# Optimization experiments

Measured on AMD Instinct MI355X. Metric: run time of the kernel, lower is better.

Reference implementation:

```python
"""One inference step of a 1-layer hybrid decoder trunk (Hymba-style parallel head groups).

Layer (post-norm, DeepNorm residual scaling, macaron channel mixing):
  x <- LN1(ALPHA*x + 0.5*SwiGLU_1(x))
  x <- LN2(ALPHA*x + W_out [ RG-LRU group (x) || DSA sparse-attention group (x) ])
  x <- LN3(ALPHA*x + 0.5*SwiGLU_2(x))
One combined input projection w_in whose columns are partitioned as
  [rnn_x | rnn_gate | q | k | v | q_idx | k_idx | w_idx]; one output projection w_out.

Inputs:
  x_prompt (BATCH, SEQ, D_MODEL), x_sample (DEC_BATCH, DEC_SEQ, D_MODEL)
  cache_k, cache_v   (DEPTH, N_POOL, PAGE_SIZE, N_KV_HEADS, HEAD_DIM)  paged attention K/V
  cache_k_idx        (DEPTH, N_POOL, PAGE_SIZE, IDX_DIM)               paged indexer keys
  state_conv         (DEPTH, DEC_BATCH, CONV_W-1, D_RNN)                last conv input rows
  state_rnn          (DEPTH, DEC_BATCH, D_RNN)                          RG-LRU hidden state
  page_table         (DEC_BATCH, N_PAGES) int32, N_PAGES = PAST_LEN // PAGE_SIZE
  then per-layer weights (leading DEPTH axis).
Output tuple:
  (y_prompt (BATCH, SEQ, D_MODEL), y_sample (DEC_BATCH, DEC_SEQ, D_MODEL),
   k_prompt (DEPTH, BATCH, SEQ, N_KV_HEADS, HEAD_DIM), v_prompt (same),
   k_idx_prompt (DEPTH, BATCH, SEQ, IDX_DIM), conv_prompt (DEPTH, BATCH, CONV_W-1, D_RNN),
   rnn_prompt (DEPTH, BATCH, D_RNN),
   k_sample (DEPTH, DEC_BATCH, DEC_SEQ, N_KV_HEADS, HEAD_DIM), v_sample (same),
   k_idx_sample (DEPTH, DEC_BATCH, DEC_SEQ, IDX_DIM), conv_sample (DEPTH, DEC_BATCH, CONV_W-1, D_RNN),
   rnn_sample (DEPTH, DEC_BATCH, D_RNN))
"""
import functools
import jax, jax.numpy as jnp
from jax import lax
import numpy as np

D_MODEL = 2048
BATCH = 2
SEQ = 4096
DEPTH = 1
DEC_BATCH = 32
DEC_SEQ = 4
PAST_LEN = 8192
PAGE_SIZE = 128

D_MIX = D_MODEL
D_RNN = D_MIX // 2
LRU_BLOCKS = 8
LRU_BW = D_RNN // LRU_BLOCKS
CONV_W = 4
LRU_C = 8.0
HEAD_DIM = 128
N_Q_HEADS = (D_MIX - D_RNN) // HEAD_DIM
N_KV_HEADS = 4
GQA_GROUP = N_Q_HEADS // N_KV_HEADS
IDX_HEADS = 8
IDX_DIM = 64
TOPK_MAX = 256
Q_BLOCK = 128
D_FF = 5504
LN_EPS = 1e-5
ALPHA = (2.0 * DEPTH) ** 0.25
BETA = (8.0 * DEPTH) ** -0.25
ATTN_SCALE = HEAD_DIM ** -0.5
IDX_SCALE = IDX_DIM ** -0.5
IDX_W_SCALE = IDX_HEADS ** -0.5
SPLIT_SIZES = (D_RNN, D_RNN, N_Q_HEADS * HEAD_DIM, N_KV_HEADS * HEAD_DIM,
               N_KV_HEADS * HEAD_DIM, IDX_HEADS * IDX_DIM, IDX_DIM, IDX_HEADS)
D_IN = sum(SPLIT_SIZES)
SPLIT_POINTS = tuple(int(s) for s in np.cumsum(SPLIT_SIZES)[:-1])


def layer_norm(x, g, b):
    xf = x.astype(jnp.float32)
    mu = jnp.mean(xf, axis=-1, keepdims=True)
    var = jnp.mean(jnp.square(xf - mu), axis=-1, keepdims=True)
    return ((xf - mu) * lax.rsqrt(var + LN_EPS) * g + b).astype(x.dtype)


def swiglu(x, w_gu, w_down):
    gate, up = jnp.split(x @ w_gu, 2, axis=-1)
    return (jax.nn.silu(gate) * up) @ w_down


def causal_conv(x, buf, w, b):
    T = x.shape[1]
    xp = jnp.concatenate([buf.astype(x.dtype), x], axis=1)
    out = b + w[0] * xp[:, 0:T]
    for j in range(1, CONV_W):
        out = out + w[j] * xp[:, j:j + T]
    return out, xp[:, -(CONV_W - 1):]


def rg_lru(xc, h0, w_a, b_a, w_i, b_i, lam):
    B, T, _ = xc.shape
    xb = xc.reshape(B, T, LRU_BLOCKS, LRU_BW)
    r = jax.nn.sigmoid((jnp.einsum('btnc,ncd->btnd', xb, w_a).reshape(B, T, D_RNN) + b_a).astype(jnp.float32))
    i = jax.nn.sigmoid((jnp.einsum('btnc,ncd->btnd', xb, w_i).reshape(B, T, D_RNN) + b_i).astype(jnp.float32))
    log_a = -LRU_C * r * jax.nn.softplus(-lam.astype(jnp.float32))
    a = jnp.exp(log_a)
    u = jnp.sqrt(-jnp.expm1(2.0 * log_a)) * i * xc.astype(jnp.float32)
    u = u.at[:, 0].add(a[:, 0] * h0.astype(jnp.float32))

    def combine(left, right):
        return (left[0] * right[0], right[0] * left[1] + right[1])

    _, h = lax.associative_scan(combine, (a, u), axis=1)
    return h, h[:, -1]


def indexer_scores(qi, wi, ki):
    s = jax.nn.relu(jnp.einsum('bqhd,bld->bqhl', qi, ki).astype(jnp.float32) * IDX_SCALE)
    return jnp.einsum('bqhl,bqh->bql', s, wi.astype(jnp.float32) * IDX_W_SCALE)


def attend_selected(q, kg, vg, valid):
    B, Q = q.shape[:2]
    qg = q.reshape(B, Q, N_KV_HEADS, GQA_GROUP, HEAD_DIM)
    logits = jnp.einsum('bqngd,bqsnd->bqngs', qg, kg).astype(jnp.float32) * ATTN_SCALE
    logits = jnp.where(valid[:, :, None, None, :], logits, -jnp.inf)
    p = jax.nn.softmax(logits, axis=-1).astype(vg.dtype)
    o = jnp.einsum('bqngs,bqsnd->bqngd', p, vg)
    return o.reshape(B, Q, N_Q_HEADS * HEAD_DIM)


def select_and_attend(q, scores, admissible, t_pos, topk, gather):
    scores = jnp.where(admissible[None], scores, -jnp.inf)
    _, idx = lax.top_k(scores, topk)
    valid = idx <= t_pos[None, :, None]
    kg, vg = gather(idx)
    return attend_selected(q, kg, vg, valid)


def prompt_sparse_attention(q, k, v, qi, ki, wi):
    B, S = q.shape[:2]
    topk = min(TOPK_MAX, S // 4)
    n_blk = S // Q_BLOCK
    key_pos = jnp.arange(S)

    def to_blocks(a):
        return jnp.moveaxis(a.reshape((B, n_blk, Q_BLOCK) + a.shape[2:]), 1, 0)

    def gather(idx):
        take = jax.vmap(lambda rows, ii: rows[ii])
        return take(k, idx), take(v, idx)

    def one_block(args):
        qb, qib, wib, blk = args
        t = blk * Q_BLOCK + jnp.arange(Q_BLOCK)
        scores = indexer_scores(qib, wib, ki)
        admissible = key_pos[None, :] <= t[:, None]
        return select_and_attend(qb, scores, admissible, t, topk, gather)

    out = lax.map(one_block, (to_blocks(q), to_blocks(qi), to_blocks(wi), jnp.arange(n_blk)))
    return jnp.moveaxis(out, 0, 1).reshape(B, S, N_Q_HEADS * HEAD_DIM)


def sample_sparse_attention(q, k, v, qi, ki, wi, cache_k, cache_v, cache_k_idx, page_table):
    B, T = q.shape[:2]
    n_past = page_table.shape[1] * PAGE_SIZE
    L = n_past + T
    topk = min(TOPK_MAX, L // 4)
    past_ki = cache_k_idx[page_table].reshape(B, n_past, IDX_DIM)
    keys_idx = jnp.concatenate([past_ki, ki.astype(past_ki.dtype)], axis=1)
    t = n_past + jnp.arange(T)
    scores = indexer_scores(qi, wi, keys_idx)
    admissible = jnp.arange(L)[None, :] <= t[:, None]

    def gather(idx):
        in_past = idx < n_past
        pidx = jnp.minimum(idx, n_past - 1)
        phys = jax.vmap(lambda pt, ii: pt[ii])(page_table, pidx // PAGE_SIZE)
        off = pidx % PAGE_SIZE
        nidx = jnp.clip(idx - n_past, 0, T - 1)
        take = jax.vmap(lambda rows, ii: rows[ii])

        def pick(pool, new):
            past_rows = pool[phys, off]
            new_rows = take(new, nidx).astype(past_rows.dtype)
            return jnp.where(in_past[..., None, None], past_rows, new_rows)

        return pick(cache_k, k), pick(cache_v, v)

    return select_and_attend(q, scores, admissible, t, topk, gather)


def decoder_layer(x, attn_fn, conv_buf, h0, ln1_g, ln1_b, ffn1_w_gu, ffn1_w_down, w_in,
                  conv_w, conv_b, lru_w_a, lru_b_a, lru_w_i, lru_b_i, lru_lambda, w_out,
                  ln2_g, ln2_b, ffn2_w_gu, ffn2_w_down, ln3_g, ln3_b):
    B, T, _ = x.shape
    x = layer_norm(ALPHA * x + 0.5 * swiglu(x, ffn1_w_gu, ffn1_w_down), ln1_g, ln1_b)
    xr, gr, q, k, v, qi, ki, wi = jnp.split(x @ w_in, SPLIT_POINTS, axis=-1)
    xc, conv_state = causal_conv(xr, conv_buf, conv_w, conv_b)
    h, h_last = rg_lru(xc, h0, lru_w_a, lru_b_a, lru_w_i, lru_b_i, lru_lambda)
    rnn_out = h.astype(x.dtype) * jax.nn.gelu(gr)
    q = q.reshape(B, T, N_Q_HEADS, HEAD_DIM)
    k = k.reshape(B, T, N_KV_HEADS, HEAD_DIM)
    v = v.reshape(B, T, N_KV_HEADS, HEAD_DIM)
    qi = qi.reshape(B, T, IDX_HEADS, IDX_DIM)
    attn_out = attn_fn(q, k, v, qi, ki, wi)
    mix = jnp.concatenate([rnn_out, attn_out.astype(x.dtype)], axis=-1) @ w_out
    x = layer_norm(ALPHA * x + mix, ln2_g, ln2_b)
    x = layer_norm(ALPHA * x + 0.5 * swiglu(x, ffn2_w_gu, ffn2_w_down), ln3_g, ln3_b)
    return x, k, v, ki, conv_state, h_last


def setup_inputs(seed: int = 0) -> dict:
    key = jax.random.key(seed)
    ks = jax.random.split(key, 32)
    n_pages = PAST_LEN // PAGE_SIZE
    n_used = DEC_BATCH * n_pages
    n_pool = n_used + n_used // 4

    def nrm(k, shape, scale):
        return jax.random.normal(k, shape, jnp.float32) * scale

    u = jax.random.uniform(ks[19], (DEPTH, D_RNN), jnp.float32, minval=0.9, maxval=0.999)
    s = u ** (1.0 / LRU_C)
    return {
        'x_prompt': nrm(ks[0], (BATCH, SEQ, D_MODEL), 1.0),
        'x_sample': nrm(ks[1], (DEC_BATCH, DEC_SEQ, D_MODEL), 1.0),
        'cache_k': nrm(ks[2], (DEPTH, n_pool, PAGE_SIZE, N_KV_HEADS, HEAD_DIM), 1.0),
        'cache_v': nrm(ks[3], (DEPTH, n_pool, PAGE_SIZE, N_KV_HEADS, HEAD_DIM), 1.0),
        'cache_k_idx': nrm(ks[4], (DEPTH, n_pool, PAGE_SIZE, IDX_DIM), 1.0),
        'state_conv': nrm(ks[5], (DEPTH, DEC_BATCH, CONV_W - 1, D_RNN), 1.0),
        'state_rnn': nrm(ks[6], (DEPTH, DEC_BATCH, D_RNN), 0.5),
        'page_table': jax.random.permutation(ks[7], n_pool)[:n_used].reshape(DEC_BATCH, n_pages).astype(jnp.int32),
        'ln1_g': 1.0 + nrm(ks[8], (DEPTH, D_MODEL), 0.01),
        'ln1_b': nrm(ks[9], (DEPTH, D_MODEL), 0.01),
        'ffn1_w_gu': nrm(ks[10], (DEPTH, D_MODEL, 2 * D_FF), D_MODEL ** -0.5),
        'ffn1_w_down': nrm(ks[11], (DEPTH, D_FF, D_MODEL), BETA * D_FF ** -0.5),
        'w_in': nrm(ks[12], (DEPTH, D_MODEL, D_IN), D_MODEL ** -0.5),
        'conv_w': nrm(ks[13], (DEPTH, CONV_W, D_RNN), CONV_W ** -0.5),
        'conv_b': nrm(ks[14], (DEPTH, D_RNN), 0.01),
        'lru_w_a': nrm(ks[15], (DEPTH, LRU_BLOCKS, LRU_BW, LRU_BW), LRU_BW ** -0.5),
        'lru_b_a': nrm(ks[16], (DEPTH, D_RNN), 0.01),
        'lru_w_i': nrm(ks[17], (DEPTH, LRU_BLOCKS, LRU_BW, LRU_BW), LRU_BW ** -0.5),
        'lru_b_i': nrm(ks[18], (DEPTH, D_RNN), 0.01),
        'lru_lambda': jnp.log(s) - jnp.log1p(-s),
        'w_out': nrm(ks[20], (DEPTH, D_MIX, D_MODEL), BETA * D_MIX ** -0.5),
        'ln2_g': 1.0 + nrm(ks[21], (DEPTH, D_MODEL), 0.01),
        'ln2_b': nrm(ks[22], (DEPTH, D_MODEL), 0.01),
        'ffn2_w_gu': nrm(ks[23], (DEPTH, D_MODEL, 2 * D_FF), D_MODEL ** -0.5),
        'ffn2_w_down': nrm(ks[24], (DEPTH, D_FF, D_MODEL), BETA * D_FF ** -0.5),
        'ln3_g': 1.0 + nrm(ks[25], (DEPTH, D_MODEL), 0.01),
        'ln3_b': nrm(ks[26], (DEPTH, D_MODEL), 0.01),
    }


def reference(x_prompt, x_sample, cache_k, cache_v, cache_k_idx, state_conv, state_rnn, page_table,
              ln1_g, ln1_b, ffn1_w_gu, ffn1_w_down, w_in, conv_w, conv_b, lru_w_a, lru_b_a,
              lru_w_i, lru_b_i, lru_lambda, w_out, ln2_g, ln2_b, ffn2_w_gu, ffn2_w_down, ln3_g, ln3_b):
    B = x_prompt.shape[0]
    y_p, y_s = x_prompt, x_sample
    kp_l, vp_l, kip_l, cp_l, hp_l = [], [], [], [], []
    ks_l, vs_l, kis_l, cs_l, hs_l = [], [], [], [], []
    for l in range(DEPTH):
        lw = dict(ln1_g=ln1_g[l], ln1_b=ln1_b[l], ffn1_w_gu=ffn1_w_gu[l], ffn1_w_down=ffn1_w_down[l],
                  w_in=w_in[l], conv_w=conv_w[l], conv_b=conv_b[l], lru_w_a=lru_w_a[l],
                  lru_b_a=lru_b_a[l], lru_w_i=lru_w_i[l], lru_b_i=lru_b_i[l],
                  lru_lambda=lru_lambda[l], w_out=w_out[l], ln2_g=ln2_g[l], ln2_b=ln2_b[l],
                  ffn2_w_gu=ffn2_w_gu[l], ffn2_w_down=ffn2_w_down[l], ln3_g=ln3_g[l], ln3_b=ln3_b[l])
        y_p, kp, vp, kip, cp, hp = decoder_layer(
            y_p, prompt_sparse_attention,
            jnp.zeros((B, CONV_W - 1, D_RNN), y_p.dtype), jnp.zeros((B, D_RNN), jnp.float32), **lw)
        sample_attn = functools.partial(sample_sparse_attention, cache_k=cache_k[l], cache_v=cache_v[l],
                                        cache_k_idx=cache_k_idx[l], page_table=page_table)
        y_s, ksm, vsm, kism, csm, hsm = decoder_layer(y_s, sample_attn, state_conv[l], state_rnn[l], **lw)
        kp_l.append(kp); vp_l.append(vp); kip_l.append(kip); cp_l.append(cp); hp_l.append(hp)
        ks_l.append(ksm); vs_l.append(vsm); kis_l.append(kism); cs_l.append(csm); hs_l.append(hsm)
    return (y_p, y_s,
            jnp.stack(kp_l), jnp.stack(vp_l), jnp.stack(kip_l), jnp.stack(cp_l), jnp.stack(hp_l),
            jnp.stack(ks_l), jnp.stack(vs_l), jnp.stack(kis_l), jnp.stack(cs_l), jnp.stack(hs_l))
```

## Files before the change

### kernel.hip

```cpp
#include <hip/hip_runtime.h>
#include <stdint.h>

namespace pg8 {
#define PG8_LAS __attribute__((address_space(3)))
typedef unsigned short bf16_t;
typedef short bf16x8 __attribute__((ext_vector_type(8)));
typedef float f32x4 __attribute__((ext_vector_type(4)));
typedef unsigned u32x4 __attribute__((ext_vector_type(4)));
constexpr int BM = 256, BK = 64, HALF = 128, HTB = HALF * BK * 2  , STAGE_BYTES = 8 * HTB, NXCD = 8, WGM = 8;

__host__ __device__ __forceinline__ int lds_byte(int r, int c) { const int st = (r >> 4) * 2 + (c >> 5), rr = r & 15, cc = c & 31, ob = rr * 64 + cc * 2; return st * 1024 + (ob ^ (((ob >> 9) & 1) << 5)); }
__host__ __device__ __forceinline__ void stage_rc(int b, int& R, int& C) { const int st = b / 1024, sb = b % 1024, swz = sb ^ (((sb >> 9) & 1) << 5); R = (st >> 1) * 16 + swz / 64; C = (st & 1) * 32 + (swz % 64) / 2; }
__host__ __device__ __forceinline__ int perm32(int rho) { const int n = rho >> 4, i = rho & 15; return 8 * (i >> 2) + 4 * n + (i & 3); }

struct Unit { int pm, pn, k0, nt, aux; };
struct Gemm { const bf16_t* A; const bf16_t* Bt; int M, N, K; };

struct StaticOrder {
    int nM, nN, nwg, G, c, ntk;
    __host__ __device__ __forceinline__ void init(int M, int N, int G_, int c_, int K_ = 0) { nM = M / BM; nN = N / BM; nwg = nM * nN; G = G_; c = c_; ntk = K_ / BK; }
    __host__ __device__ __forceinline__ bool next(int i, Unit& u) const {
        const long L = (long)i * G + c; if (L >= nwg) return false;
        int wgid = (int)L; { const int q = nwg / NXCD, r = nwg % NXCD, xcd = wgid % NXCD, off = wgid / NXCD; wgid = (xcd < r ? xcd * (q + 1) : r * (q + 1) + (xcd - r) * q) + off; }
        const int nig = WGM * nN, gid = wgid / nig, fm = gid * WGM, gsz = (nM - fm) < WGM ? (nM - fm) : WGM;
        u.pm = fm + ((wgid % nig) % gsz); u.pn = (wgid % nig) / gsz; u.k0 = 0; u.nt = ntk; u.aux = -1; return true;
    }
    __device__ __forceinline__ void a_ready(const Unit&) const {}
    __device__ __forceinline__ void done(const Unit&) const {}
};

__device__ __forceinline__ unsigned cvt_pk_bf16(float lo, float hi) { unsigned r; asm volatile("v_cvt_pk_bf16_f32 %0, %1, %2" : "=v"(r) : "v"(lo), "v"(hi)); return r; }
typedef float f32x2 __attribute__((ext_vector_type(2)));

template <class Epi, class Sched, bool ALIGN_EPI = false, bool SP2 = false>
__device__ __forceinline__ void gemm_phase(PG8_LAS unsigned char* lds, const Gemm g, const Sched& S, const Epi& E) {
    int tid_v = threadIdx.x; asm volatile("" : "+v"(tid_v));
    const int tid = tid_v, wid = __builtin_amdgcn_readfirstlane(tid >> 6), lane = tid & 63, wr = wid >> 2, wc = wid & 3, fr = lane & 15, fq = lane >> 4;
    const int K = g.K;
    unsigned voffA[2], voffB[2];
#pragma unroll
    for (int i = 0; i < 2; ++i) { int R, C; stage_rc(tid * 16 + i * 8192, R, C); const int Rb = Epi::PERM ? ((R & ~31) + perm32(R & 31)) : R;
        voffA[i] = (unsigned)(R * K + C) * 2u; voffB[i] = (unsigned)(Rb * K + C) * 2u; }
    const size_t kstep = (size_t)(BK * 2);
    const size_t hstep = (size_t)HALF * K * 2;
    const size_t tstep = 2 * hstep;
    const unsigned ldsw = (unsigned)wid * 1024u;
    const int aoff = lds_byte(wr * 64 + fr, fq * 8), boff = lds_byte(wc * 32 + fr, fq * 8);
#define PG8_SA(b, h) (((b) * 2 + (h)) * HTB)
#define PG8_SB(b, h) ((4 + (b) * 2 + (h)) * HTB)
#define PG8_STAGE(bufoff, gbase, voff) do { _Pragma("unroll") for (int _i = 0; _i < 2; ++_i) \
        __builtin_amdgcn_global_load_lds((const unsigned*)((const char*)(gbase) + (voff)[_i]), (PG8_LAS unsigned*)(lds + (bufoff) + ldsw + _i * 8192), 16, 0, 0); } while (0)
#define PG8_LDA(dst, b, h) do { _Pragma("unroll") for (int m = 0; m < 4; ++m) _Pragma("unroll") for (int k = 0; k < 2; ++k) dst[m][k] = *(const PG8_LAS bf16x8*)(lds + PG8_SA(b, h) + aoff + m * 2048 + k * 1024); } while (0)
#define PG8_LDB(dst, b, h) do { _Pragma("unroll") for (int n = 0; n < 2; ++n) _Pragma("unroll") for (int k = 0; k < 2; ++k) dst[n][k] = *(const PG8_LAS bf16x8*)(lds + PG8_SB(b, h) + boff + n * 2048 + k * 1024); } while (0)
#define PG8_MMA(ai, bj, At, Bt) do { __builtin_amdgcn_s_setprio(1); _Pragma("unroll") for (int m = 0; m < 4; ++m) _Pragma("unroll") for (int n = 0; n < 2; ++n) _Pragma("unroll") for (int k = 0; k < 2; ++k) \
        acc[ai][bj][m][n] = __builtin_amdgcn_mfma_f32_16x16x32_bf16(Bt[n][k], At[m][k], acc[ai][bj][m][n], 0, 0, 0); __builtin_amdgcn_s_setprio(0); } while (0)
#define PG8_WAIT_V(n) asm volatile("s_waitcnt vmcnt(" #n ")" ::: "memory")
#define PG8_WAIT_L(n) asm volatile("s_waitcnt lgkmcnt(" #n ")" ::: "memory")
#define PG8_BAR __builtin_amdgcn_s_barrier()
#define PG8_SCHED __builtin_amdgcn_sched_barrier(0)
    Unit cur, nxt; int ui = 0;
    if (!S.next(0, cur)) return;
    f32x4 acc[2][2][4][2];
#pragma unroll
    for (int a = 0; a < 2; ++a)
#pragma unroll
        for (int b = 0; b < 2; ++b)
#pragma unroll
            for (int m = 0; m < 4; ++m)
#pragma unroll
                for (int n = 0; n < 2; ++n) acc[a][b][m][n] = (f32x4){0.f, 0.f, 0.f, 0.f};
    bf16x8 At[4][2], B0[2][2], B1[2][2];
    const char* cA = (const char*)g.A + (size_t)cur.pm * tstep + (size_t)cur.k0 * 2; const char* cB = (const char*)g.Bt + (size_t)cur.pn * tstep + (size_t)cur.k0 * 2;
    S.a_ready(cur);
    if constexpr (SP2) {
        PG8_STAGE(PG8_SB(0, 0), cB, voffB); PG8_STAGE(PG8_SB(0, 1), cB + hstep, voffB); PG8_STAGE(PG8_SA(0, 0), cA, voffA); PG8_STAGE(PG8_SA(0, 1), cA + hstep, voffA);
        if (wr == 1) PG8_BAR;
        PG8_WAIT_V(2); PG8_BAR;
        PG8_STAGE(PG8_SB(1, 0), cB + kstep, voffB); PG8_STAGE(PG8_SA(1, 0), cA + kstep, voffA); PG8_STAGE(PG8_SB(1, 1), cB + hstep + kstep, voffB);
        PG8_WAIT_V(6); PG8_BAR;
    } else {
        PG8_STAGE(PG8_SB(0, 0), cB, voffB); PG8_STAGE(PG8_SA(0, 0), cA, voffA); PG8_STAGE(PG8_SB(0, 1), cB + hstep, voffB); PG8_STAGE(PG8_SA(0, 1), cA + hstep, voffA);
        if (wr == 1) PG8_BAR;
        PG8_WAIT_V(4); PG8_BAR;
        PG8_STAGE(PG8_SB(1, 0), cB + kstep, voffB); PG8_STAGE(PG8_SA(1, 0), cA + kstep, voffA); PG8_STAGE(PG8_SB(1, 1), cB + hstep + kstep, voffB);
        PG8_WAIT_V(6); PG8_BAR;
    }
    for (;;) {
        const bool has_next = S.next(ui + 1, nxt);
        const char* nA = has_next ? (const char*)g.A + (size_t)nxt.pm * tstep + (size_t)nxt.k0 * 2 : cA; const char* nB = has_next ? (const char*)g.Bt + (size_t)nxt.pn * tstep + (size_t)nxt.k0 * 2 : cB;
        const int nt = cur.nt;
        for (int t = 0; t < nt; t += 2) {
            const bool last = (t == nt - 2);
            const char* a1 = cA + (size_t)(t + 1) * kstep;
            const char* a2 = last ? nA : cA + (size_t)(t + 2) * kstep; const char* b2 = last ? nB : cB + (size_t)(t + 2) * kstep;
            const char* a3 = a2 + kstep; const char* b3 = b2 + kstep;
            if (last && has_next) S.a_ready(nxt);
            if constexpr (SP2) {
            PG8_LDB(B0, 0, 0); PG8_LDB(B1, 0, 1); PG8_SCHED; PG8_LDA(At, 0, 0); PG8_STAGE(PG8_SA(1, 1), a1 + hstep, voffA);
            PG8_WAIT_V(8); PG8_WAIT_L(0); PG8_BAR; PG8_MMA(0, 0, At, B0); PG8_MMA(0, 1, At, B1); PG8_BAR; PG8_SCHED;
            PG8_LDA(At, 0, 1); PG8_STAGE(PG8_SB(0, 0), b2, voffB); PG8_STAGE(PG8_SB(0, 1), b2 + hstep, voffB); PG8_STAGE(PG8_SA(0, 0), a2, voffA);
            PG8_WAIT_V(8); PG8_WAIT_L(0); PG8_BAR; PG8_MMA(1, 0, At, B0); PG8_MMA(1, 1, At, B1); PG8_BAR; PG8_SCHED;
            PG8_LDB(B0, 1, 0); PG8_LDB(B1, 1, 1); PG8_SCHED; PG8_LDA(At, 1, 0); PG8_STAGE(PG8_SA(0, 1), a2 + hstep, voffA);
            PG8_WAIT_V(8); PG8_WAIT_L(0); PG8_BAR; PG8_MMA(0, 0, At, B0); PG8_MMA(0, 1, At, B1); PG8_BAR; PG8_SCHED;
            PG8_LDA(At, 1, 1); PG8_STAGE(PG8_SB(1, 0), b3, voffB); PG8_STAGE(PG8_SB(1, 1), b3 + hstep, voffB); PG8_STAGE(PG8_SA(1, 0), a3, voffA);
            PG8_WAIT_V(8); PG8_WAIT_L(0); PG8_BAR; PG8_MMA(1, 0, At, B0); PG8_MMA(1, 1, At, B1); PG8_BAR; PG8_SCHED;
            } else {
            PG8_LDB(B0, 0, 0); PG8_SCHED; PG8_LDA(At, 0, 0); PG8_STAGE(PG8_SA(1, 1), a1 + hstep, voffA);
            PG8_WAIT_L(8); PG8_BAR; PG8_WAIT_L(0); PG8_MMA(0, 0, At, B0); PG8_BAR; PG8_SCHED;
            PG8_LDB(B1, 0, 1); PG8_STAGE(PG8_SB(0, 0), b2, voffB);
            PG8_BAR; PG8_WAIT_L(0); PG8_MMA(0, 1, At, B1); PG8_BAR;
            PG8_LDA(At, 0, 1); PG8_STAGE(PG8_SA(0, 0), a2, voffA);
            PG8_BAR; PG8_WAIT_L(0); PG8_MMA(1, 0, At, B0); PG8_BAR; PG8_SCHED;
            PG8_STAGE(PG8_SB(0, 1), b2 + hstep, voffB);
            PG8_WAIT_V(6); PG8_BAR; PG8_MMA(1, 1, At, B1); PG8_BAR;
            PG8_LDB(B0, 1, 0); PG8_SCHED; PG8_LDA(At, 1, 0); PG8_STAGE(PG8_SA(0, 1), a2 + hstep, voffA);
            PG8_WAIT_L(8); PG8_BAR; PG8_WAIT_L(0); PG8_MMA(0, 0, At, B0); PG8_BAR; PG8_SCHED;
            PG8_LDB(B1, 1, 1); PG8_STAGE(PG8_SB(1, 0), b3, voffB);
            PG8_BAR; PG8_WAIT_L(0); PG8_MMA(0, 1, At, B1); PG8_BAR;
            PG8_LDA(At, 1, 1); PG8_STAGE(PG8_SA(1, 0), a3, voffA);
            PG8_BAR; PG8_WAIT_L(0); PG8_MMA(1, 0, At, B0); PG8_BAR; PG8_SCHED;
            PG8_STAGE(PG8_SB(1, 1), b3 + hstep, voffB);
            PG8_WAIT_V(6); PG8_BAR; PG8_MMA(1, 1, At, B1); PG8_BAR;
            }
        }
        if constexpr (ALIGN_EPI) { if (wr == 0) PG8_BAR; }
        if constexpr (!Epi::AFTER_DRAIN) { E(acc, cur, wr, wc, fr, fq); S.done(cur); }
        if (!has_next) break;
#pragma unroll
        for (int a = 0; a < 2; ++a)
#pragma unroll
            for (int b = 0; b < 2; ++b)
#pragma unroll
                for (int m = 0; m < 4; ++m)
#pragma unroll
                    for (int n = 0; n < 2; ++n) acc[a][b][m][n] = (f32x4){0.f, 0.f, 0.f, 0.f};
        cur = nxt; cA = nA; cB = nB; ++ui;
        if constexpr (ALIGN_EPI) { if (wr == 1) PG8_BAR; }
    }
    PG8_WAIT_V(0);
    if constexpr (!ALIGN_EPI) { if (wr == 0) PG8_BAR; }
    PG8_BAR;
    if constexpr (Epi::AFTER_DRAIN) { E.fused(acc, cur, wr, wc, fr, fq, lds, wid, lane); S.done(cur); }
#undef PG8_SA
#undef PG8_SB
#undef PG8_STAGE
#undef PG8_LDA
#undef PG8_LDB
#undef PG8_MMA
#undef PG8_WAIT_V
#undef PG8_WAIT_L
#undef PG8_BAR
#undef PG8_SCHED
}

}

#define XB_TMO      128
#define XB_XCNT(j)  (256  + 64 * (j))
#define XB_XSUB(j)  (1280 + 64 * (j))
#define XB_XGEN(j)  (2304 + 64 * (j))
#define XB_TOP      3328
#define XB_TOPGEN   3392
#define XCD_BAR_WORDS 3456
#define XB_SPIN_CAP (1u << 18)
#define LAS __attribute__((address_space(3)))

__device__ __forceinline__ unsigned xb_ld(unsigned* p)              { return __hip_atomic_load(p, __ATOMIC_RELAXED, __HIP_MEMORY_SCOPE_AGENT); }
__device__ __forceinline__ unsigned xb_add(unsigned* p, unsigned v) { return __hip_atomic_fetch_add(p, v, __ATOMIC_RELAXED, __HIP_MEMORY_SCOPE_AGENT); }
__device__ __forceinline__ unsigned xb_xcc_id() { return (unsigned)__builtin_amdgcn_s_getreg((3 << 11) | 20) & 0xFu; }
#define XB_SPIN(cond, bar) do { unsigned _sp = 0; while (cond) { __builtin_amdgcn_s_sleep(1); \
    if ((++_sp & 255u) == 0u) { if (xb_ld(&(bar)[XB_TMO])) break; if (_sp > XB_SPIN_CAP) { atomicAdd(&(bar)[XB_TMO], 1u); break; } } } } while (0)

struct XcdBarrier {
    unsigned* bar; unsigned x;
    volatile LAS unsigned* st;
};

__device__ __forceinline__ XcdBarrier xcd_barrier_post(unsigned* bar, volatile LAS unsigned* st) {
    XcdBarrier b; b.bar = bar; b.x = xb_xcc_id(); b.st = st;
    if (threadIdx.x == 0) (void)xb_add(&bar[XB_XCNT(b.x)], 1u);
    return b;
}
__device__ __forceinline__ void xcd_barrier_complete(unsigned* bar, unsigned x, unsigned& nloc, unsigned& nx) {
    const unsigned G = gridDim.x * gridDim.y * gridDim.z;
    unsigned sum, cnt, mine, sp = 0u;
    for (;;) {
        sum = 0u; cnt = 0u; mine = 0u;
#pragma unroll
        for (unsigned j = 0; j < 16; ++j) { const unsigned c = xb_ld(&bar[XB_XCNT(j)]); sum += c; cnt += (c > 0u) ? 1u : 0u; mine = (j == x) ? c : mine; }
        if (sum == G) break;
        __builtin_amdgcn_s_sleep(1);
        if ((++sp & 255u) == 0u) { if (xb_ld(&bar[XB_TMO])) break; if (sp > XB_SPIN_CAP) { atomicAdd(&bar[XB_TMO], 1u); break; } }
    }
    nloc = mine > 0u ? mine : 1u; nx = cnt > 0u ? cnt : 1u;
}

__device__ __forceinline__ void xcd_barrier(const XcdBarrier& b) {
    asm volatile("s_waitcnt vmcnt(0)" ::: "memory");
    __syncthreads();
    if (threadIdx.x == 0) {
        unsigned* bar = b.bar;
        __builtin_amdgcn_s_waitcnt(0);
        unsigned nloc = b.st[0], nx = b.st[1];
        if (nloc == 0u) { xcd_barrier_complete(bar, b.x, nloc, nx); b.st[0] = nloc; b.st[1] = nx; }
        const unsigned old = xb_add(&bar[XB_XSUB(b.x)], 1u);
        const unsigned gen = old / nloc;
        if (old + 1u == (gen + 1u) * nloc) {
            __builtin_amdgcn_fence(__ATOMIC_RELEASE, "agent");
            asm volatile("s_waitcnt vmcnt(0)" ::: "memory");
            const unsigned og = xb_add(&bar[XB_TOP], 1u);
            const unsigned tg = og / nx;
            if (og + 1u == (tg + 1u) * nx) xb_add(&bar[XB_TOPGEN], 1u);
            else XB_SPIN(xb_ld(&bar[XB_TOPGEN]) == tg, bar);
            __builtin_amdgcn_fence(__ATOMIC_ACQUIRE, "agent");
            xb_add(&bar[XB_XGEN(b.x)], 1u);
            asm volatile("s_waitcnt vmcnt(0)" ::: "memory");
        } else {
            XB_SPIN(xb_ld(&bar[XB_XGEN(b.x)]) == gen, bar);
            __builtin_amdgcn_fence(__ATOMIC_ACQUIRE, "agent");
            asm volatile("s_waitcnt vmcnt(0)" ::: "memory");
        }
    }
    __syncthreads();
}


namespace {
typedef unsigned short bf16_t;
typedef float f32x4 __attribute__((ext_vector_type(4)));
typedef unsigned u32x4 __attribute__((ext_vector_type(4)));
typedef unsigned u32x2 __attribute__((ext_vector_type(2)));

constexpr int D = 2048, SEQ = 4096, NB = 2, MP = NB * SEQ, DB = 32, DS = 4, MS = DB * DS, MT = MP + MS, MPAD = 8448;
constexpr int DFF = 5504, DRNN = 1024, HD = 128, NKV = 4, IDH = 8, IDD = 64, DIN = 4680, DINP = 4864;
constexpr int NPAGES = 64, PAGE = 128, NPAST = NPAGES * PAGE, LS = NPAST + DS, TOPK = 256;
constexpr int C_XR = 0, C_GR = 1024, C_Q = 2048, C_K = 3072, C_V = 3584, C_QI = 4096, C_KI = 4608, C_WI = 4672;
constexpr float ALPHA = 1.189207115002721f, LN_EPS = 1e-5f, ATTN_SCALE = 0.08838834764831845f, IDX_SCALE = 0.125f, IDX_W_SCALE = 0.35355339059327373f;
constexpr size_t O_YP = 0, O_YS = 16777216, O_KP = 17039360, O_VP = 21233664, O_KIP = 25427968, O_CP = 25952256, O_HP = 25958400,
                 O_KS = 25960448, O_VS = 26025984, O_KIS = 26091520, O_CS = 26099712, O_HS = 26198016;
constexpr int SCS_LD = 8256;
constexpr int ZLD = DINP;

constexpr size_t al256(size_t x) { return (x + 255) & ~(size_t)255; }
constexpr size_t WS_CTL = 0;
constexpr size_t CTL_BYTES = 65536;
constexpr size_t WS_WGU1 = WS_CTL + CTL_BYTES;
constexpr size_t WS_WD1 = WS_WGU1 + al256((size_t)2 * DFF * D * 2);
constexpr size_t WS_WIN = WS_WD1 + al256((size_t)D * DFF * 2);
constexpr size_t WS_WOUT = WS_WIN + al256((size_t)DINP * D * 2);
constexpr size_t WS_WGU2 = WS_WOUT + al256((size_t)D * D * 2);
constexpr size_t WS_WD2 = WS_WGU2 + al256((size_t)2 * DFF * D * 2);
constexpr size_t WS_XB = WS_WD2 + al256((size_t)D * DFF * 2);
constexpr size_t WS_H = WS_XB + al256((size_t)MPAD * D * 2);
constexpr size_t WS_T = WS_H + al256((size_t)MPAD * DFF * 2);
constexpr size_t WS_X1 = WS_T + al256((size_t)MPAD * D * 4);
constexpr size_t WS_X2 = WS_X1 + al256((size_t)MPAD * D * 4);
constexpr size_t WS_XR = WS_X2 + al256((size_t)MPAD * D * 4);
constexpr size_t WS_GG = WS_XR + al256((size_t)MPAD * DRNN * 4);
constexpr size_t WS_QI = WS_GG + al256((size_t)MPAD * DRNN * 4);
constexpr size_t WS_WI = WS_QI + al256((size_t)MPAD * 512 * 4);
constexpr size_t WS_KIH = WS_WI + al256((size_t)MPAD * 8 * 4);
constexpr size_t WS_KIL = WS_KIH + al256((size_t)MPAD * 64 * 2);
constexpr size_t WS_ZEND = WS_KIL + al256((size_t)MPAD * 64 * 2);
constexpr size_t WS_CATB = WS_ZEND;
constexpr size_t WS_HL = WS_CATB + al256((size_t)MPAD * D * 2);
constexpr size_t WS_PP = WS_HL + al256((size_t)MT * DRNN * 4);
constexpr size_t WS_GI = WS_PP + al256((size_t)MT * DRNN * 4);
constexpr size_t WS_SCP = WS_GI + al256((size_t)MT * DRNN * 4);
constexpr size_t WS_SCS = WS_SCP + al256((size_t)MP * SEQ * 4);
constexpr size_t WS_SEL = WS_SCS + al256((size_t)MS * SCS_LD * 4);
constexpr size_t WS_NSEL = WS_SEL + al256((size_t)MT * TOPK * 4);
constexpr size_t WS_SUMA = WS_NSEL + al256((size_t)MT * 4);
constexpr size_t WS_SUMH = WS_SUMA + al256((size_t)130 * DRNN * 4);
constexpr size_t WS_WAT = WS_SUMH + al256((size_t)130 * DRNN * 4);
constexpr size_t WS_WIT = WS_WAT + al256((size_t)8 * 128 * 128 * 2);
constexpr size_t WS_BM = WS_WIT + al256((size_t)8 * 128 * 128 * 2);
constexpr size_t WS_QB = WS_BM + al256((size_t)MP * 64 * 8);
constexpr size_t WS_KB = WS_QB + al256((size_t)MPAD * 1024 * 2);
constexpr size_t WS_VB = WS_KB + al256((size_t)MPAD * 512 * 2);
constexpr size_t WS_END = WS_VB + al256((size_t)MPAD * 512 * 2);
constexpr size_t WS_PS = WS_END;
constexpr size_t WS_END2 = WS_PS + al256((size_t)21 * MS * D * 4);
constexpr size_t WS_CTR = WS_CTL + 32768;

constexpr int NWAVES = 8, NTHREADS = 512;
#ifndef MID_DUP
#define MID_DUP 0
#endif
#ifndef REP_G
#define REP_G 1
#endif
#ifndef REP_T
#define REP_T 1
#endif
#ifndef REP_5
#define REP_5 2
#endif
constexpr int LDS_STAGE = 131072, LDS_MISC = 134144, LDS_BYTES = 135168;

struct Params {
    const float* in[27];
    float* out;
    unsigned char* ws;
    int ph_lo, ph_hi, li, pad_;
};

__device__ __forceinline__ unsigned cvt_pk_bf16(float lo, float hi) { unsigned r; asm volatile("v_cvt_pk_bf16_f32 %0, %1, %2" : "=v"(r) : "v"(lo), "v"(hi)); return r; }
__device__ __forceinline__ int fresh_tid() { int t = threadIdx.x; asm volatile("" : "+v"(t)); return t; }
__device__ __forceinline__ float sigmoidf_(float x) { return 1.0f / (1.0f + expf(-x)); }
__device__ __forceinline__ float gelu_tanh(float x) { return 0.5f * x * (1.0f + tanhf(0.7978845608028654f * (x + 0.044715f * x * x * x))); }
__device__ __forceinline__ bf16_t f2bf(float f) { return (bf16_t)(cvt_pk_bf16(f, 0.f) & 0xffffu); }

struct EpiSwiGLU {
    static constexpr bool PERM = true, AFTER_DRAIN = false;
    bf16_t* H;
    __device__ __forceinline__ void operator()(const f32x4 (&acc)[2][2][4][2], const pg8::Unit& u, int wr, int wc, int fr, int fq) const {
        const int row0 = u.pm * 256 + wr * 64 + fr, col0 = u.pn * 128 + wc * 32 + 8 * fq;
#pragma unroll
        for (int ai = 0; ai < 2; ++ai)
#pragma unroll
            for (int m = 0; m < 4; ++m) {
                bf16_t* rowp = H + (size_t)(row0 + ai * 128 + m * 16) * DFF + col0;
                float h[8];
#pragma unroll
                for (int n = 0; n < 2; ++n)
#pragma unroll
                    for (int j = 0; j < 4; ++j) {
                        const float g = acc[ai][0][m][n][j], up = acc[ai][1][m][n][j];
                        const float sg = __builtin_amdgcn_rcpf(1.0f + __builtin_amdgcn_exp2f(-1.4426950408889634f * g));
                        h[n * 4 + j] = g * sg * up;
                    }
                u32x4 w; w.x = cvt_pk_bf16(h[0], h[1]); w.y = cvt_pk_bf16(h[2], h[3]); w.z = cvt_pk_bf16(h[4], h[5]); w.w = cvt_pk_bf16(h[6], h[7]);
                *(u32x4*)rowp = w;
            }
    }
};
struct EpiResid {
    static constexpr bool PERM = false, AFTER_DRAIN = false;
    const float* Xp; const float* Xs; float* T; float s;
    __device__ __forceinline__ void operator()(const f32x4 (&acc)[2][2][4][2], const pg8::Unit& u, int wr, int wc, int fr, int fq) const {
        const int row0 = u.pm * 256 + wr * 64 + fr, col0 = u.pn * 256 + wc * 32 + 4 * fq;
#pragma unroll
        for (int ai = 0; ai < 2; ++ai)
#pragma unroll
            for (int m = 0; m < 4; ++m) {
                const int row = row0 + ai * 128 + m * 16;
                if (row < MT) {
                    const float* xr = (row < MP) ? Xp + (size_t)row * D + col0 : Xs + (size_t)(row - MP) * D + col0;
                    float* tr = T + (size_t)row * D + col0;
#pragma unroll
                    for (int bj = 0; bj < 2; ++bj)
#pragma unroll
                        for (int n = 0; n < 2; ++n) { const f32x4 xv = *(const f32x4*)(xr + bj * 128 + n * 16); *(f32x4*)(tr + bj * 128 + n * 16) = xv * ALPHA + acc[ai][bj][m][n] * s; }
                }
            }
    }
};
struct EpiF32 {
    static constexpr bool PERM = false, AFTER_DRAIN = false;
    float* C; int ldc;
    __device__ __forceinline__ void operator()(const f32x4 (&acc)[2][2][4][2], const pg8::Unit& u, int wr, int wc, int fr, int fq) const {
        const int row0 = u.pm * 256 + wr * 64 + fr, col0 = u.pn * 256 + wc * 32 + 4 * fq;
#pragma unroll
        for (int ai = 0; ai < 2; ++ai)
#pragma unroll
            for (int m = 0; m < 4; ++m) {
                float* rowp = C + (size_t)(row0 + ai * 128 + m * 16) * ldc + col0;
#pragma unroll
                for (int bj = 0; bj < 2; ++bj)
#pragma unroll
                    for (int n = 0; n < 2; ++n) *(f32x4*)(rowp + bj * 128 + n * 16) = acc[ai][bj][m][n];
            }
    }
};


struct EpiWin {
    static constexpr bool PERM = false, AFTER_DRAIN = false;
    float* XR; float* GG; bf16_t* QB; bf16_t* KB; bf16_t* VB; float* QI; bf16_t* KIH; bf16_t* KIL; float* WI; float* out;
    template <class F> __device__ __forceinline__ void each(const f32x4 (&acc)[2][2][4][2], const pg8::Unit& u, int wr, int wc, int fr, int fq, F f) const {
        const int row0 = u.pm * 256 + wr * 64 + fr, cl = wc * 32 + 4 * fq;
#pragma unroll
        for (int ai = 0; ai < 2; ++ai)
#pragma unroll
            for (int m = 0; m < 4; ++m)
#pragma unroll
                for (int bj = 0; bj < 2; ++bj)
#pragma unroll
                    for (int n = 0; n < 2; ++n) f(row0 + ai * 128 + m * 16, cl + 128 * bj + 16 * n, acc[ai][bj][m][n]);
    }
    static __device__ __forceinline__ u32x2 pk4(const f32x4 v) { u32x2 w; w.x = cvt_pk_bf16(v[0], v[1]); w.y = cvt_pk_bf16(v[2], v[3]); return w; }
    __device__ __forceinline__ void operator()(const f32x4 (&acc)[2][2][4][2], const pg8::Unit& u, int wr, int wc, int fr, int fq) const {
        const int pn = u.pn;
        if (pn < 4) each(acc, u, wr, wc, fr, fq, [&](int row, int c, const f32x4 v) { *(f32x4*)(XR + (size_t)row * DRNN + pn * 256 + c) = v; });
        else if (pn < 8) each(acc, u, wr, wc, fr, fq, [&](int row, int c, const f32x4 v) { *(f32x4*)(GG + (size_t)row * DRNN + (pn - 4) * 256 + c) = (f32x4){gelu_tanh(v[0]), gelu_tanh(v[1]), gelu_tanh(v[2]), gelu_tanh(v[3])}; });
        else if (pn < 12) each(acc, u, wr, wc, fr, fq, [&](int row, int c, const f32x4 v) { *(u32x2*)(QB + (size_t)row * 1024 + (pn - 8) * 256 + c) = pk4(v); });
        else if (pn < 16) {
            bf16_t* B = (pn < 14) ? KB : VB; const size_t op = (pn < 14) ? O_KP : O_VP, os = (pn < 14) ? O_KS : O_VS; const int c0 = (pn & 1) * 256;
            each(acc, u, wr, wc, fr, fq, [&](int row, int c, const f32x4 v) {
                *(u32x2*)(B + (size_t)row * 512 + c0 + c) = pk4(v);
                if (row < MT) *(f32x4*)(out + (row < MP ? op + (size_t)row * 512 : os + (size_t)(row - MP) * 512) + c0 + c) = v; });
        }
        else if (pn < 18) each(acc, u, wr, wc, fr, fq, [&](int row, int c, const f32x4 v) { *(f32x4*)(QI + (size_t)row * 512 + (pn - 16) * 256 + c) = v; });
        else each(acc, u, wr, wc, fr, fq, [&](int row, int c, const f32x4 v) {
            if (c < 64) {
                const u32x2 h = pk4(v);
                u32x2 l; l.x = cvt_pk_bf16(v[0] - __uint_as_float(h.x << 16), v[1] - __uint_as_float(h.x & 0xffff0000u)); l.y = cvt_pk_bf16(v[2] - __uint_as_float(h.y << 16), v[3] - __uint_as_float(h.y & 0xffff0000u));
                *(u32x2*)(KIH + (size_t)row * 64 + c) = h; *(u32x2*)(KIL + (size_t)row * 64 + c) = l;
                if (row < MT) *(f32x4*)(out + (row < MP ? O_KIP + (size_t)row * 64 : O_KIS + (size_t)(row - MP) * 64) + c) = v;
            } else if (c < 72) *(f32x4*)(WI + (size_t)row * 8 + (c - 64)) = v; });
    }
};


struct SplitOrder {
    pg8::StaticOrder base; int G, c, nmine, npiece, ntk, nN;
    __device__ __forceinline__ void init(int N, int K, int G_, int c_) { base.init(MP, N, G_, c_, K); G = G_; c = c_; nN = N / 256; ntk = K / 64; npiece = ntk / 4; nmine = (c_ < base.nwg) ? (base.nwg - c_ + G_ - 1) / G_ : 0; }
    __device__ __forceinline__ bool next(int i, pg8::Unit& u) const {
        if (i < nmine) return base.next(i, u);
        const int mi = (i - nmine) * G + c; if (mi >= npiece * nN) return false;
        const int kp = mi / nN; u.pm = MP / 256; u.pn = mi % nN; u.k0 = kp * 256; u.nt = (kp == npiece - 1) ? ntk - 4 * (npiece - 1) : 4; u.aux = kp; return true;
    }
    __device__ __forceinline__ void a_ready(const pg8::Unit&) const {}
    __device__ __forceinline__ void done(const pg8::Unit&) const {}
};
struct EpiResidSplit {
    static constexpr bool PERM = false, AFTER_DRAIN = false;
    const float* X; float* T; float* PS; float s;
    __device__ __forceinline__ void operator()(const f32x4 (&acc)[2][2][4][2], const pg8::Unit& u, int wr, int wc, int fr, int fq) const {
        const int col0 = u.pn * 256 + wc * 32 + 4 * fq;
        if (u.aux < 0) {
            const int row0 = u.pm * 256 + wr * 64 + fr;
#pragma unroll
            for (int ai = 0; ai < 2; ++ai)
#pragma unroll
                for (int m = 0; m < 4; ++m) {
                    const size_t off = (size_t)(row0 + ai * 128 + m * 16) * D + col0;
#pragma unroll
                    for (int bj = 0; bj < 2; ++bj)
#pragma unroll
                        for (int n = 0; n < 2; ++n) { const f32x4 xv = *(const f32x4*)(X + off + bj * 128 + n * 16); *(f32x4*)(T + off + bj * 128 + n * 16) = xv * ALPHA + acc[ai][bj][m][n] * s; }
                }
        } else {
            float* slab = PS + (size_t)u.aux * MS * D;
#pragma unroll
            for (int m = 0; m < 4; ++m) {
                float* rp = slab + (size_t)(wr * 64 + m * 16 + fr) * D + col0;
#pragma unroll
                for (int bj = 0; bj < 2; ++bj)
#pragma unroll
                    for (int n = 0; n < 2; ++n) *(f32x4*)(rp + bj * 128 + n * 16) = acc[0][bj][m][n];
            }
        }
    }
};

template <int MODE>
__device__ __forceinline__ void transpose_cvt(const float* __restrict__ W, int K, int N, int Npad, bf16_t* __restrict__ Wt, PG8_LAS float* tile) {
    const int tid = fresh_tid(), ntn = Npad / 64, ntk = K / 64, ntiles = ntn * ntk;
    for (int t = blockIdx.x; t < ntiles; t += gridDim.x) {
        const int tn = t % ntn, tk = t / ntn, n0 = tn * 64, k0 = tk * 64;
        int s0;
        if (MODE == 1) { const int tile256 = n0 >> 8, j = n0 & 255; s0 = (j < 128) ? tile256 * 128 + j : DFF + tile256 * 128 + (j - 128); } else s0 = n0;
#pragma unroll
        for (int i = 0; i < 8; ++i) {
            const int e = tid + 512 * i, k = e >> 6, n = e & 63;
            tile[k * 65 + n] = (MODE == 1 || s0 + n < N) ? W[(size_t)(k0 + k) * N + s0 + n] : 0.f;
        }
        __syncthreads();
        {
            const int n = tid >> 3, kq = (tid & 7) * 8;
            float v[8];
#pragma unroll
            for (int j = 0; j < 8; ++j) v[j] = tile[(kq + j) * 65 + n];
            u32x4 w; w.x = cvt_pk_bf16(v[0], v[1]); w.y = cvt_pk_bf16(v[2], v[3]); w.z = cvt_pk_bf16(v[4], v[5]); w.w = cvt_pk_bf16(v[6], v[7]);
            *(u32x4*)(Wt + (size_t)(n0 + n) * K + k0 + kq) = w;
        }
        __syncthreads();
    }
}
__device__ __forceinline__ void cvt_x(const float* __restrict__ xp, const float* __restrict__ xs, bf16_t* __restrict__ XB) {
    const size_t n4 = (size_t)MPAD * D / 4;
    for (size_t i = (size_t)blockIdx.x * NTHREADS + threadIdx.x; i < n4; i += (size_t)gridDim.x * NTHREADS) {
        const size_t e = i * 4, row = e / D;
        f32x4 v = (f32x4){0.f, 0.f, 0.f, 0.f};
        if (row < (size_t)MP) v = *(const f32x4*)(xp + e); else if (row < (size_t)MT) v = *(const f32x4*)(xs + (e - (size_t)MP * D));
        u32x2 w; w.x = cvt_pk_bf16(v[0], v[1]); w.y = cvt_pk_bf16(v[2], v[3]);
        *(u32x2*)(XB + e) = w;
    }
}
__device__ __forceinline__ void ln_phase(const float* __restrict__ T, const float* __restrict__ g, const float* __restrict__ b, float* __restrict__ Xo, bf16_t* __restrict__ Xb,
                                         const float* __restrict__ PS, int npiece, const float* __restrict__ Xs, float sres) {
    const int tid_ = fresh_tid(), lane = tid_ & 63, wave = tid_ >> 6;
    for (int row = blockIdx.x * NWAVES + wave; row < MT; row += gridDim.x * NWAVES) {
        f32x4 v[8]; float s = 0.f;
        if (row < MP) {
            const float* tr = T + (size_t)row * D + lane * 4;
#pragma unroll
            for (int i = 0; i < 8; ++i) v[i] = *(const f32x4*)(tr + 256 * i);
        } else {
            const size_t ro = (size_t)(row - MP) * D + lane * 4;
#pragma unroll
            for (int i = 0; i < 8; ++i) v[i] = (f32x4){0.f, 0.f, 0.f, 0.f};
#pragma unroll 1
            for (int pz = 0; pz < npiece; ++pz) {
                const float* sp = PS + (size_t)pz * MS * D + ro;
#pragma unroll
                for (int i = 0; i < 8; ++i) v[i] += *(const f32x4*)(sp + 256 * i);
            }
#pragma unroll
            for (int i = 0; i < 8; ++i) v[i] = *(const f32x4*)(Xs + ro + 256 * i) * ALPHA + v[i] * sres;
        }
#pragma unroll
        for (int i = 0; i < 8; ++i) s += (v[i][0] + v[i][1]) + (v[i][2] + v[i][3]);
#pragma unroll
        for (int o = 32; o >= 1; o >>= 1) s += __shfl_xor(s, o);
        const float mean = s * (1.0f / D);
        float q = 0.f;
#pragma unroll
        for (int i = 0; i < 8; ++i) { const f32x4 d = v[i] - mean; q += (d[0] * d[0] + d[1] * d[1]) + (d[2] * d[2] + d[3] * d[3]); }
#pragma unroll
        for (int o = 32; o >= 1; o >>= 1) q += __shfl_xor(q, o);
        const float rstd = rsqrtf(q * (1.0f / D) + LN_EPS);
        const float* gq = g; const float* bq = b; asm volatile("" : "+s"(gq), "+s"(bq));
#pragma unroll
        for (int i = 0; i < 8; ++i) {
            const f32x4 o = (v[i] - mean) * rstd * *(const f32x4*)(gq + lane * 4 + 256 * i) + *(const f32x4*)(bq + lane * 4 + 256 * i);
            if (Xo) *(f32x4*)(Xo + (size_t)row * D + lane * 4 + 256 * i) = o;
            if (Xb) { u32x2 w; w.x = cvt_pk_bf16(o[0], o[1]); w.y = cvt_pk_bf16(o[2], o[3]); *(u32x2*)(Xb + (size_t)row * D + lane * 4 + 256 * i) = w; }
        }
    }
}

typedef short bf16x8 __attribute__((ext_vector_type(8)));
typedef float f32x16 __attribute__((ext_vector_type(16)));
__device__ __forceinline__ int crow(int reg, int h) { return (reg & 3) + 8 * (reg >> 2) + 4 * h; }
constexpr int LRU_CH = 64, LRU_NCHUNK = MT / LRU_CH  , LRU_PCHUNK = MP / LRU_CH  , LRU_CPB = SEQ / LRU_CH  ;
constexpr int L_XCF = 0, L_XCB = 32768, L_AA = 50176, L_UU = 82944, XCB_PITCH = 272;
__device__ __forceinline__ void lru_local_unit(const Params& p, PG8_LAS unsigned char* lds, int u) {
    const int tid = fresh_tid(), lane = tid & 63, wave = tid >> 6;
    unsigned char* ws = p.ws;
    const float* XR = (const float*)(ws + WS_XR);
    const float* state_conv = p.in[5]; const float* state_rnn = p.in[6];
    const float* cw = p.in[13]; const float* cb = p.in[14];
    const float* ba = p.in[16]; const float* bi = p.in[18]; const float* lam = p.in[19];
    const bf16_t* WAt = (const bf16_t*)(ws + WS_WAT); const bf16_t* WIt = (const bf16_t*)(ws + WS_WIT);
    float* HL = (float*)(ws + WS_HL); float* PP = (float*)(ws + WS_PP); float* SUMA = (float*)(ws + WS_SUMA); float* SUMH = (float*)(ws + WS_SUMH);
    float* out = p.out;
    PG8_LAS float* XCF = (PG8_LAS float*)(lds + L_XCF); PG8_LAS float* AA = (PG8_LAS float*)(lds + L_AA); PG8_LAS float* UU = (PG8_LAS float*)(lds + L_UU);
    {
        const int ck = u >> 3, nb = u & 7;
        {
            const int c = tid & 127, rg = tid >> 7, ch = nb * 128 + c;
            const float w0 = cw[ch], w1 = cw[DRNN + ch], w2 = cw[2 * DRNN + ch], w3 = cw[3 * DRNN + ch], cbv = cb[ch];
            if (ck < LRU_PCHUNK) {
                const int b = ck / LRU_CPB, t0 = (ck % LRU_CPB) * LRU_CH + rg * 16;
                const float* zc = XR + (size_t)(b * SEQ) * DRNN + ch;
                float x0 = (t0 - 3 >= 0) ? zc[(size_t)(t0 - 3) * DRNN] : 0.f, x1 = (t0 - 2 >= 0) ? zc[(size_t)(t0 - 2) * DRNN] : 0.f, x2 = (t0 - 1 >= 0) ? zc[(size_t)(t0 - 1) * DRNN] : 0.f;
#pragma unroll
                for (int i = 0; i < 16; ++i) {
                    const int t = t0 + i, lr = rg * 16 + i;
                    const float x3 = zc[(size_t)t * DRNN];
                    const float xc = cbv + w0 * x0 + w1 * x1 + w2 * x2 + w3 * x3;
                    XCF[lr * 128 + c] = xc;
                    *(PG8_LAS bf16_t*)(lds + L_XCB + lr * XCB_PITCH + c * 2) = f2bf(xc);
                    if (t >= SEQ - 3) out[O_CP + (size_t)(b * 3 + (t - (SEQ - 3))) * DRNN + ch] = x3;
                    x0 = x1; x1 = x2; x2 = x3;
                }
            } else {
#pragma unroll
                for (int i = 0; i < 16; ++i) {
                    const int lr = rg * 16 + i, rs = (ck - LRU_PCHUNK) * LRU_CH + lr, bs = rs >> 2, tt = rs & 3;
                    float xv[4];
#pragma unroll
                    for (int j = 0; j < 4; ++j) { const int pp = tt + j; xv[j] = (pp < 3) ? state_conv[(size_t)(bs * 3 + pp) * DRNN + ch] : XR[(size_t)(MP + bs * DS + pp - 3) * DRNN + ch]; }
                    const float xc = cbv + w0 * xv[0] + w1 * xv[1] + w2 * xv[2] + w3 * xv[3];
                    XCF[lr * 128 + c] = xc;
                    *(PG8_LAS bf16_t*)(lds + L_XCB + lr * XCB_PITCH + c * 2) = f2bf(xc);
                    if (tt >= 1) out[O_CS + (size_t)(bs * 3 + (tt - 1)) * DRNN + ch] = xv[3];
                }
            }
        }
        __syncthreads();
        {
            const int mt = wave >> 2, nt = wave & 3, r = lane & 31, kh = lane >> 5;
            f32x16 acc_a, acc_i;
#pragma unroll
            for (int i = 0; i < 16; ++i) { acc_a[i] = 0.f; acc_i[i] = 0.f; }
            const bf16_t* wa = WAt + (size_t)nb * 16384 + (size_t)(nt * 32 + r) * 128 + kh * 8;
            const bf16_t* wi = WIt + (size_t)nb * 16384 + (size_t)(nt * 32 + r) * 128 + kh * 8;
#pragma unroll
            for (int ks = 0; ks < 8; ++ks) {
                const bf16x8 af = *(const PG8_LAS bf16x8*)(lds + L_XCB + (mt * 32 + r) * XCB_PITCH + (ks * 16 + kh * 8) * 2);
                const bf16x8 bfa = *(const bf16x8*)(wa + ks * 16);
                const bf16x8 bfi = *(const bf16x8*)(wi + ks * 16);
                acc_a = __builtin_amdgcn_mfma_f32_32x32x16_bf16(af, bfa, acc_a, 0, 0, 0);
                acc_i = __builtin_amdgcn_mfma_f32_32x32x16_bf16(af, bfi, acc_i, 0, 0, 0);
            }
            const int col = nt * 32 + r, ch = nb * 128 + col, hh = lane >> 5;
            const float l = lam[ch], sp = (-l > 20.f) ? -l : log1pf(expf(-l)), bac = ba[ch], bic = bi[ch];
#pragma unroll
            for (int i = 0; i < 16; ++i) {
                const int lr = mt * 32 + crow(i, hh);
                const float xc = XCF[lr * 128 + col];
                const float rg = sigmoidf_(acc_a[i] + bac), ig = sigmoidf_(acc_i[i] + bic);
                const float log_a = -8.0f * rg * sp;
                AA[lr * 128 + col] = expf(log_a);
                UU[lr * 128 + col] = sqrtf(-expm1f(2.0f * log_a)) * ig * xc;
            }
        }
        __syncthreads();
        {
            const int c = tid & 127, sg = tid >> 7, ch = nb * 128 + c;
            PG8_LAS float* SEG = (PG8_LAS float*)(lds + L_XCF);
            float hv[16], pv[16];
            float h = 0.f, P = 1.f;
            const bool prompt = ck < LRU_PCHUNK;
#pragma unroll
            for (int i = 0; i < 16; ++i) {
                const int lr = sg * 16 + i;
                const float a = AA[lr * 128 + c], uu = UU[lr * 128 + c];
                if (!prompt && (i & 3) == 0) { h = state_rnn[(size_t)(((ck - LRU_PCHUNK) * LRU_CH + lr) >> 2) * DRNN + ch]; P = 0.f; }
                h = a * h + uu; P *= a;
                hv[i] = h; pv[i] = P;
            }
            SEG[(sg * 128 + c) * 2] = P; SEG[(sg * 128 + c) * 2 + 1] = h;
            __syncthreads();
            float cin = 0.f, pin = 1.f;
            if (prompt) {
#pragma unroll
                for (int s2 = 0; s2 < 3; ++s2) if (s2 < sg) { const float ps = SEG[(s2 * 128 + c) * 2], hs = SEG[(s2 * 128 + c) * 2 + 1]; cin = ps * cin + hs; pin *= ps; }
            }
#pragma unroll
            for (int i = 0; i < 16; ++i) {
                const int lr = sg * 16 + i;
                const size_t g = (size_t)(ck * LRU_CH + lr) * DRNN + ch;
                const float hf = prompt ? hv[i] + pv[i] * cin : hv[i];
                HL[g] = hf; PP[g] = prompt ? pv[i] * pin : 0.f;
                if (!prompt && (i & 3) == 3) out[O_HS + (size_t)(((ck - LRU_PCHUNK) * LRU_CH + lr) >> 2) * DRNN + ch] = hf;
            }
            if (sg == 3) { SUMA[(size_t)ck * DRNN + ch] = prompt ? pv[15] * pin : 0.f; SUMH[(size_t)ck * DRNN + ch] = prompt ? hv[15] + pv[15] * cin : 0.f; }
        }
        __syncthreads();
    }
}
__device__ __forceinline__ void lru_fixup_unit(const Params& p, int ck) {
    const int tid = fresh_tid(), ch = tid * 2;
    unsigned char* ws = p.ws;
    const float* GG = (const float*)(ws + WS_GG);
    const float* HL = (const float*)(ws + WS_HL); const float* PP = (const float*)(ws + WS_PP); const float* SUMA = (const float*)(ws + WS_SUMA); const float* SUMH = (const float*)(ws + WS_SUMH);
    bf16_t* CATB = (bf16_t*)(ws + WS_CATB); float* PS = (float*)(ws + WS_PS);
    typedef float f32x2 __attribute__((ext_vector_type(2)));
    f32x2 carry = (f32x2){0.f, 0.f};
    const bool prompt = ck < LRU_PCHUNK;
    if (prompt) {
        const int b = ck / LRU_CPB, kk = ck % LRU_CPB;
#pragma unroll 4
        for (int j = 0; j < kk; ++j) {
            const f32x2 A = *(const f32x2*)(SUMA + (size_t)(b * LRU_CPB + j) * DRNN + ch), Hh = *(const f32x2*)(SUMH + (size_t)(b * LRU_CPB + j) * DRNN + ch);
            carry = A * carry + Hh;
        }
    }
#pragma unroll 4
    for (int lr = 0; lr < LRU_CH; ++lr) {
        const size_t grow = (size_t)(ck * LRU_CH + lr);
        const f32x2 hl = *(const f32x2*)(HL + grow * DRNN + ch), pp = *(const f32x2*)(PP + grow * DRNN + ch), gg = *(const f32x2*)(GG + grow * DRNN + ch);
        const f32x2 h = hl + pp * carry;
        *(unsigned*)(CATB + grow * D + ch) = cvt_pk_bf16(h.x * gg.x, h.y * gg.y);
        if (prompt && (ck % LRU_CPB) == LRU_CPB - 1 && lr == LRU_CH - 1) *(f32x2*)(p.out + O_HP + (size_t)(ck / LRU_CPB) * DRNN + ch) = h;
    }
}


constexpr int IDX_SPLIT = 1;
constexpr int SCP_LD = 4096, SCS_LDL = 8200;
__device__ __forceinline__ unsigned fkey(float f) { const unsigned u = __float_as_uint(f); return (u & 0x80000000u) ? ~u : (u | 0x80000000u); }
__device__ __forceinline__ int mbcnt64(unsigned long long m) { return (int)__builtin_amdgcn_mbcnt_hi((unsigned)(m >> 32), __builtin_amdgcn_mbcnt_lo((unsigned)m, 0u)); }
template <int NB> __device__ __forceinline__ int wave_sum_small(unsigned c) {
    int t = 0;
#pragma unroll
    for (int b = 0; b < NB; ++b) t += __popcll(__ballot((c >> b) & 1u)) << b;
    return t;
}
__device__ __forceinline__ void split8(const f32x4 a, const f32x4 b, bf16x8& hi, bf16x8& lo) {
    u32x4 h; h.x = cvt_pk_bf16(a[0], a[1]); h.y = cvt_pk_bf16(a[2], a[3]); h.z = cvt_pk_bf16(b[0], b[1]); h.w = cvt_pk_bf16(b[2], b[3]);
    u32x4 l;
    l.x = cvt_pk_bf16(a[0] - __uint_as_float(h.x << 16), a[1] - __uint_as_float(h.x & 0xffff0000u));
    l.y = cvt_pk_bf16(a[2] - __uint_as_float(h.y << 16), a[3] - __uint_as_float(h.y & 0xffff0000u));
    l.z = cvt_pk_bf16(b[0] - __uint_as_float(h.z << 16), b[1] - __uint_as_float(h.z & 0xffff0000u));
    l.w = cvt_pk_bf16(b[2] - __uint_as_float(h.w << 16), b[3] - __uint_as_float(h.w & 0xffff0000u));
    hi = __builtin_bit_cast(bf16x8, h); lo = __builtin_bit_cast(bf16x8, l);
}
struct IdxQ { bf16x8 hi[4], lo[4]; float w[16]; };
struct IdxRaw { f32x4 v[8]; };
struct IdxKey { bf16x8 hi[4], lo[4]; };
__device__ __forceinline__ void idx_load_q(IdxQ& q, const float* QI, const float* WI, int grow0, int lane) {
    const int rho = lane & 31, kh = lane >> 5, ql = 2 * ((rho >> 2) & 1) + (rho >> 4), head = 4 * ((rho >> 3) & 1) + (rho & 3);
    const float* src = QI + (size_t)(grow0 + ql) * 512 + head * IDD + kh * 8;
#pragma unroll
    for (int ks = 0; ks < 4; ++ks) { const f32x4 a = *(const f32x4*)(src + ks * 16), b = *(const f32x4*)(src + ks * 16 + 4); split8(a, b, q.hi[ks], q.lo[ks]); }
#pragma unroll
    for (int e = 0; e < 2; ++e) {
        const float* wsrc = WI + (size_t)(grow0 + 2 * kh + e) * 8;
        const f32x4 a = *(const f32x4*)wsrc, b = *(const f32x4*)(wsrc + 4);
#pragma unroll
        for (int i = 0; i < 4; ++i) { q.w[e * 8 + i] = a[i] * IDX_W_SCALE; q.w[e * 8 + 4 + i] = b[i] * IDX_W_SCALE; }
    }
}
__device__ __forceinline__ void idx_load_raw(IdxRaw& raw, const float* kp) {
#pragma unroll
    for (int ks = 0; ks < 4; ++ks) { raw.v[2 * ks] = *(const f32x4*)(kp + ks * 16); raw.v[2 * ks + 1] = *(const f32x4*)(kp + ks * 16 + 4); }
}
__device__ __forceinline__ void idx_cvt_key(const IdxRaw& raw, IdxKey& k) {
#pragma unroll
    for (int ks = 0; ks < 4; ++ks) split8(raw.v[2 * ks], raw.v[2 * ks + 1], k.hi[ks], k.lo[ks]);
}
__device__ __forceinline__ void idx_load_keyb(IdxKey& k, const bf16_t* ph, const bf16_t* pl) {
#pragma unroll
    for (int ks = 0; ks < 4; ++ks) { k.hi[ks] = *(const bf16x8*)(ph + ks * 16); if (IDX_SPLIT == 3) k.lo[ks] = *(const bf16x8*)(pl + ks * 16); else k.lo[ks] = k.hi[ks]; }
}
__device__ __forceinline__ void idx_tile(const IdxQ& q, const IdxKey& k, float (&s)[2]) {
    f32x16 acc;
#pragma unroll
    for (int i = 0; i < 16; ++i) acc[i] = 0.f;
#pragma unroll
    for (int ks = 0; ks < 4; ++ks) {
        acc = __builtin_amdgcn_mfma_f32_32x32x16_bf16(q.hi[ks], k.hi[ks], acc, 0, 0, 0);
        if (IDX_SPLIT == 3) { acc = __builtin_amdgcn_mfma_f32_32x32x16_bf16(q.hi[ks], k.lo[ks], acc, 0, 0, 0); acc = __builtin_amdgcn_mfma_f32_32x32x16_bf16(q.lo[ks], k.hi[ks], acc, 0, 0, 0); }
    }
#pragma unroll
    for (int e = 0; e < 2; ++e) {
        float t = 0.f;
#pragma unroll
        for (int i = 0; i < 8; ++i) t += fmaxf(acc[e * 8 + i] * IDX_SCALE, 0.f) * q.w[e * 8 + i];
        s[e] = t;
    }
}
template <int NJ>
__device__ __forceinline__ void select_row(const PG8_LAS float* sc, int n, int lane, unsigned long long* bm_row) {
    constexpr int NG = (NJ + 7) / 8;
    unsigned v[NJ];
    const int nj = __builtin_amdgcn_readfirstlane((n + 63) >> 6), ng = (nj + 7) >> 3;
    const PG8_LAS float* pl = sc + lane;
#pragma unroll
    for (int j = 0; j < NJ; ++j) { const unsigned k = fkey(pl[j * 64]); v[j] = (lane < n - j * 64) ? k : 0u; }
    unsigned T = 1u; int need = 1 << 30;
    if (n > TOPK) {
        unsigned prefix = 0u; bool exact = false;
        for (int bit = 31; bit >= 0; --bit) {
            const unsigned cand = prefix | (1u << bit);
            int cnt = 0;
#pragma unroll
            for (int g = 0; g < NG; ++g) if (g < ng) {
#pragma unroll
                for (int jj = 0; jj < 8; ++jj) if (g * 8 + jj < NJ) cnt += __popcll(__ballot(v[g * 8 + jj] >= cand));
            }
            if (cnt >= TOPK) prefix = cand;
            if (cnt == TOPK) { exact = true; break; }
        }
        T = prefix;
        if (!exact) {
            int cgt = 0;
#pragma unroll
            for (int g = 0; g < NG; ++g) if (g < ng) {
#pragma unroll
                for (int jj = 0; jj < 8; ++jj) if (g * 8 + jj < NJ) cgt += __popcll(__ballot(v[g * 8 + jj] > T));
            }
            need = TOPK - cgt;
        }
    }
    int base_eq = 0; unsigned long long mymask = 0ull;
#pragma unroll
    for (int j = 0; j < NJ; ++j) if (j < nj) {
        const bool gt = v[j] > T, eq = v[j] == T;
        const unsigned long long eqm = __ballot(eq);
        const bool s = gt || (eq && (base_eq + mbcnt64(eqm)) < need);
        const unsigned long long sm = __ballot(s);
        base_eq += __popcll(eqm);
        if (lane == j) mymask = sm;
    }
    bm_row[lane] = mymask;
}
__device__ __forceinline__ void select_row_wg(const PG8_LAS float* sc, int n, PG8_LAS int* sel, volatile PG8_LAS int* red) {
    constexpr int NC = 17;
    const int tid_ = fresh_tid(), lane = tid_ & 63, wave = __builtin_amdgcn_readfirstlane(tid_ >> 6);
    unsigned v[NC];
    const PG8_LAS float* pl = sc + wave * NC * 64 + lane;
    const int nrem = n - wave * NC * 64;
#pragma unroll
    for (int j = 0; j < NC; ++j) { const unsigned k = fkey(pl[j * 64]); v[j] = (lane < nrem - j * 64) ? k : 0u; }
    unsigned prefix = 0u; bool exact = false; int it = 0;
    for (int bit = 31; bit >= 0; --bit, ++it) {
        const unsigned cand = prefix | (1u << bit);
        int wc = 0;
#pragma unroll
        for (int j = 0; j < NC; ++j) wc += __popcll(__ballot(v[j] >= cand));
        if (lane == 0) red[(it & 1) * 8 + wave] = wc;
        __syncthreads();
        int cnt = 0;
#pragma unroll
        for (int w = 0; w < 8; ++w) cnt += red[(it & 1) * 8 + w];
        if (cnt >= TOPK) prefix = cand;
        if (cnt == TOPK) { exact = true; break; }
    }
    const unsigned T = prefix;
    unsigned cg = 0u, ce = 0u;
#pragma unroll
    for (int j = 0; j < NC; ++j) { cg += (v[j] > T) ? 1u : 0u; ce += (v[j] == T) ? 1u : 0u; }
    const int wg_ = wave_sum_small<5>(cg), we_ = wave_sum_small<5>(ce);
    __syncthreads();
    if (lane == 0) { red[16 + wave] = wg_; red[24 + wave] = we_; }
    __syncthreads();
    int tot_gt = 0, eq_before = 0, gt_before = 0;
#pragma unroll
    for (int w = 0; w < 8; ++w) { const int g = red[16 + w], e = red[24 + w]; tot_gt += g; if (w < wave) { gt_before += g; eq_before += e; } }
    const int need = exact ? (1 << 30) : TOPK - tot_gt;
    int base_sel = gt_before + (eq_before < need ? eq_before : need), base_eq = eq_before;
    int ln = lane; asm volatile("" : "+v"(ln));
#pragma unroll
    for (int j = 0; j < NC; ++j) {
        const bool gt = v[j] > T, eq = v[j] == T;
        const unsigned long long eqm = __ballot(eq);
        const bool s = gt || (eq && (base_eq + mbcnt64(eqm)) < need);
        const unsigned long long sm = __ballot(s);
        if (s) sel[base_sel + mbcnt64(sm)] = (wave * NC + j) * 64 + ln;
        base_eq += __popcll(eqm); base_sel += __popcll(sm);
    }
    __syncthreads();
}
__device__ __forceinline__ void idx_sample_score_unit(const Params& p, int bs, int pg8) {
    const int tid_ = fresh_tid(), lane = tid_ & 63, wave = __builtin_amdgcn_readfirstlane(tid_ >> 6), r = lane & 31, kh = lane >> 5;
    unsigned char* ws = p.ws;
    const float* QI = (const float*)(ws + WS_QI); const float* WI = (const float*)(ws + WS_WI); float* SCS = (float*)(ws + WS_SCS);
    const bf16_t* KIH = (const bf16_t*)(ws + WS_KIH); const bf16_t* KIL = (const bf16_t*)(ws + WS_KIL);
    const float* cache_ki = p.in[4]; const int* page_table = (const int*)p.in[7];
    IdxQ q; idx_load_q(q, QI, WI, MP + bs * DS, lane);
    const int pg = pg8 * 8 + wave, phys = page_table[bs * NPAGES + pg];
    const float* pbase = cache_ki + (size_t)phys * PAGE * IDD + (size_t)r * IDD + kh * 8;
    float* out0 = SCS + (size_t)(bs * DS + 2 * kh) * SCS_LD;
    IdxRaw raw; idx_load_raw(raw, pbase);
    IdxKey k;
#pragma unroll
    for (int tt = 0; tt < 4; ++tt) {
        idx_cvt_key(raw, k);
        if (tt < 3) idx_load_raw(raw, pbase + (size_t)(tt + 1) * 32 * IDD);
        float s[2]; idx_tile(q, k, s);
        const int col = pg * PAGE + tt * 32 + r;
        out0[col] = s[0]; out0[SCS_LD + col] = s[1];
    }
    if (pg8 == 0 && wave == 0) {
        const size_t kr = (size_t)(MP + bs * DS + (r & 3)) * IDD + kh * 8;
        idx_load_keyb(k, KIH + kr, KIL + kr);
        float s[2]; idx_tile(q, k, s);
        if (r < DS) { out0[NPAST + r] = s[0]; out0[SCS_LD + NPAST + r] = s[1]; }
    }
}
__device__ __forceinline__ void idx_prompt_unit(const Params& p, PG8_LAS unsigned char* lds, int s, bool do_select = true) {
    const int tid_ = fresh_tid(), lane = tid_ & 63, wave = __builtin_amdgcn_readfirstlane(tid_ >> 6), r = lane & 31, kh = lane >> 5;
    unsigned char* ws = p.ws;
    const float* QI = (const float*)(ws + WS_QI); const float* WI = (const float*)(ws + WS_WI); unsigned long long* BM = (unsigned long long*)(ws + WS_BM);
    const bf16_t* KIH = (const bf16_t*)(ws + WS_KIH); const bf16_t* KIL = (const bf16_t*)(ws + WS_KIL);
    PG8_LAS float* sc = (PG8_LAS float*)lds;
    const int b = s & 1, q0 = (s >> 1) * 8, grow0 = b * SEQ + q0, ntile = (q0 + 8 + 31) >> 5;
    IdxQ qa, qb; idx_load_q(qa, QI, WI, grow0, lane); idx_load_q(qb, QI, WI, grow0 + 4, lane);
    const size_t kbase = (size_t)(b * SEQ + r) * IDD + kh * 8;
    IdxKey kn;
    if (wave < ntile) idx_load_keyb(kn, KIH + kbase + (size_t)wave * 32 * IDD, KIL + kbase + (size_t)wave * 32 * IDD);
    for (int t = wave; t < ntile; t += NWAVES) {
        const IdxKey k = kn;
        if (t + NWAVES < ntile) idx_load_keyb(kn, KIH + kbase + (size_t)(t + NWAVES) * 32 * IDD, KIL + kbase + (size_t)(t + NWAVES) * 32 * IDD);
        float sa[2], sb[2]; idx_tile(qa, k, sa); idx_tile(qb, k, sb);
        const int col = t * 32 + r;
        sc[(2 * kh) * SCP_LD + col] = sa[0]; sc[(2 * kh + 1) * SCP_LD + col] = sa[1];
        sc[(4 + 2 * kh) * SCP_LD + col] = sb[0]; sc[(5 + 2 * kh) * SCP_LD + col] = sb[1];
    }
    __syncthreads();
    if (do_select) select_row<64>(sc + wave * SCP_LD, q0 + wave + 1, lane, BM + (size_t)(grow0 + wave) * 64);
}
__device__ __forceinline__ unsigned wq_next(unsigned* ctr, PG8_LAS unsigned char* lds) {
    volatile PG8_LAS unsigned* slot = (volatile PG8_LAS unsigned*)(lds + LDS_MISC + 64);
    __syncthreads();
    if (threadIdx.x == 0) *slot = atomicAdd(ctr, 1u);
    __syncthreads();
    return *slot;
}

constexpr int G_SC = 0, G_SEL = 32800, G_RED = 33824, G_QS = 34304, G_PS = 38400, G_KP = 46592, G_VP = 48640, G_OP = 50688;
__device__ __forceinline__ void sample_row_unit(const Params& p, PG8_LAS unsigned char* lds, int rs) {
    const int tid = fresh_tid(), lane = tid & 63, wave = tid >> 6;
    unsigned char* ws = p.ws;
    const bf16_t* QB = (const bf16_t*)(ws + WS_QB); const float* SCS = (const float*)(ws + WS_SCS);
    const float* cache_k = p.in[2]; const float* cache_v = p.in[3]; const int* page_table = (const int*)p.in[7];
    bf16_t* CATB = (bf16_t*)(ws + WS_CATB); float* PS = (float*)(ws + WS_PS);
    const int row = MP + rs, b = rs / DS, n = NPAST + (rs % DS) + 1;
    PG8_LAS float* sc = (PG8_LAS float*)(lds + G_SC);
    PG8_LAS int* sel = (PG8_LAS int*)(lds + G_SEL);
    PG8_LAS float* qs = (PG8_LAS float*)(lds + G_QS);
    PG8_LAS float* ps = (PG8_LAS float*)(lds + G_PS);
    PG8_LAS unsigned long long* kps = (PG8_LAS unsigned long long*)(lds + G_KP);
    PG8_LAS unsigned long long* vps = (PG8_LAS unsigned long long*)(lds + G_VP);
    PG8_LAS float* op = (PG8_LAS float*)(lds + G_OP);
    for (int e = tid; e < SCS_LDL; e += NTHREADS) sc[e] = SCS[(size_t)rs * SCS_LD + e];
    { const bf16_t* z = QB + (size_t)row * 1024; qs[tid] = __uint_as_float((unsigned)z[tid] << 16); qs[tid + 512] = __uint_as_float((unsigned)z[tid + 512] << 16); }
    __syncthreads();
    select_row_wg(sc, n, sel, (volatile PG8_LAS int*)(lds + G_RED));
    if (tid < TOPK) {
        const int idx = sel[tid];
        const float* kp; const float* vp;
        if (idx < NPAST) { const size_t prow = (size_t)page_table[b * NPAGES + idx / PAGE] * PAGE + (idx % PAGE); kp = cache_k + prow * 512; vp = cache_v + prow * 512; }
        else { const size_t zr = (size_t)(b * DS + idx - NPAST); kp = p.out + O_KS + zr * 512; vp = p.out + O_VS + zr * 512; }
        kps[tid] = (unsigned long long)kp; vps[tid] = (unsigned long long)vp;
    }
    __syncthreads();
    {
        const int j = tid & 255, hg = tid >> 8;
        const float* kp = (const float*)kps[j] + hg * 256;
#pragma unroll
        for (int n2 = 0; n2 < 2; ++n2) {
            float d0 = 0.f, d1 = 0.f;
            const PG8_LAS float* q0 = qs + (4 * hg + 2 * n2) * HD; const PG8_LAS float* q1 = q0 + HD;
#pragma unroll 8
            for (int d = 0; d < HD; d += 4) {
                const f32x4 k4 = *(const f32x4*)(kp + n2 * HD + d);
                d0 += q0[d] * k4[0] + q0[d + 1] * k4[1] + q0[d + 2] * k4[2] + q0[d + 3] * k4[3];
                d1 += q1[d] * k4[0] + q1[d + 1] * k4[1] + q1[d + 2] * k4[2] + q1[d + 3] * k4[3];
            }
            ps[(4 * hg + 2 * n2) * TOPK + j] = d0 * ATTN_SCALE; ps[(4 * hg + 2 * n2 + 1) * TOPK + j] = d1 * ATTN_SCALE;
        }
    }
    __syncthreads();
    {
        float v[4]; float m = -INFINITY;
#pragma unroll
        for (int i = 0; i < 4; ++i) { v[i] = ps[wave * TOPK + lane + 64 * i]; m = fmaxf(m, v[i]); }
#pragma unroll
        for (int o = 32; o >= 1; o >>= 1) m = fmaxf(m, __shfl_xor(m, o));
        float sum = 0.f;
#pragma unroll
        for (int i = 0; i < 4; ++i) { v[i] = expf(v[i] - m); sum += v[i]; }
#pragma unroll
        for (int o = 32; o >= 1; o >>= 1) sum += __shfl_xor(sum, o);
        const float inv = 1.0f / sum;
#pragma unroll
        for (int i = 0; i < 4; ++i) ps[wave * TOPK + lane + 64 * i] = v[i] * inv;
    }
    __syncthreads();
    {
        const int o4 = tid & 255, kq = tid >> 8, hq = o4 >> 5, d = (o4 & 31) * 4, nkv = hq >> 1;
        f32x4 acc = (f32x4){0.f, 0.f, 0.f, 0.f};
#pragma unroll 8
        for (int j = kq * 128; j < kq * 128 + 128; ++j) acc += *(const f32x4*)((const float*)vps[j] + nkv * HD + d) * ps[hq * TOPK + j];
        if (kq == 1) *(PG8_LAS f32x4*)(op + o4 * 4) = acc;
        __syncthreads();
        if (kq == 0) {
            acc += *(const PG8_LAS f32x4*)(op + o4 * 4);
            u32x2 w; w.x = cvt_pk_bf16(acc[0], acc[1]); w.y = cvt_pk_bf16(acc[2], acc[3]);
            *(u32x2*)(CATB + (size_t)row * D + 1024 + o4 * 4) = w;
        }
    }
    __syncthreads();
}

typedef short s16x4 __attribute__((ext_vector_type(4)));
constexpr int A_KP = 272, A_VP = 320, A_KBYTES = 64 * A_KP, A_VBYTES = 64 * A_VP, A_STAGE = A_KBYTES + A_VBYTES;
constexpr float A_SC = 0.08838834764831845f * 1.4426950408889634f;
__device__ __forceinline__ float xhalf_max(float x) { const auto sw = __builtin_amdgcn_permlane32_swap(__float_as_uint(x), __float_as_uint(x), false, false); return fmaxf(__uint_as_float(sw[0]), __uint_as_float(sw[1])); }
__device__ __forceinline__ float xhalf_sum(float x) { const auto sw = __builtin_amdgcn_permlane32_swap(__float_as_uint(x), __float_as_uint(x), false, false); return __uint_as_float(sw[0]) + __uint_as_float(sw[1]); }
__device__ __forceinline__ void attn_dense_unit(const Params& p, PG8_LAS unsigned char* lds, int b, int n, int qb) {
    const int tid = fresh_tid(), lane = tid & 63, wave = __builtin_amdgcn_readfirstlane(tid >> 6), r = lane & 31, kh = lane >> 5;
    unsigned char* ws = p.ws;
    const bf16_t* QB = (const bf16_t*)(ws + WS_QB); const bf16_t* KB = (const bf16_t*)(ws + WS_KB); const bf16_t* VB = (const bf16_t*)(ws + WS_VB);
    const unsigned long long* BM = (const unsigned long long*)(ws + WS_BM);
    bf16_t* CATB = (bf16_t*)(ws + WS_CATB); float* PS = (float*)(ws + WS_PS);
    const int q = qb * 128 + wave * 16 + (r & 15), head = 2 * n + (r >> 4);
    const size_t qrow = (size_t)b * SEQ + q;
    bf16x8 qf[8];
#pragma unroll
    for (int ks = 0; ks < 8; ++ks) qf[ks] = *(const bf16x8*)(QB + qrow * 1024 + head * HD + ks * 16 + kh * 8);
    f32x16 O[4];
#pragma unroll
    for (int dt = 0; dt < 4; ++dt)
#pragma unroll
        for (int i = 0; i < 16; ++i) O[dt][i] = 0.f;
    float m = -INFINITY, l = 0.f;
    const int ntile = 2 * qb + 2, qmax_w = qb * 128 + wave * 16 + 15;
    const int srow = tid >> 4, sch = tid & 15;
    const bf16_t* kg = KB + ((size_t)b * SEQ + srow) * 512 + n * HD + sch * 8;
    const bf16_t* vg = VB + ((size_t)b * SEQ + srow) * 512 + n * HD + sch * 8;
    u32x4 kst[2], vst[2];
#define A_GLOAD(t) do { _Pragma("unroll") for (int _i = 0; _i < 2; ++_i) { kst[_i] = *(const u32x4*)(kg + (size_t)((t) * 64 + _i * 32) * 512); vst[_i] = *(const u32x4*)(vg + (size_t)((t) * 64 + _i * 32) * 512); } } while (0)
#define A_LSTORE(buf) do { _Pragma("unroll") for (int _i = 0; _i < 2; ++_i) { *(PG8_LAS u32x4*)(lds + (buf) * A_STAGE + (srow + _i * 32) * A_KP + sch * 16) = kst[_i]; \
        *(PG8_LAS u32x4*)(lds + (buf) * A_STAGE + A_KBYTES + (srow + _i * 32) * A_VP + sch * 16) = vst[_i]; } } while (0)
    A_GLOAD(0); A_LSTORE(0);
    unsigned long long mw = BM[qrow * 64];
    __syncthreads();
    const int i16 = lane & 15, g2 = (lane >> 4) & 1;
    const int vlane_off = (4 * kh + (i16 >> 2)) * A_VP + (16 * g2 + 4 * (i16 & 3)) * 2;
    for (int t = 0; t < ntile; ++t) {
        const bool more = (t + 1 < ntile);
        if (more) A_GLOAD(t + 1);
        const unsigned long long mw_next = more ? BM[qrow * 64 + t + 1] : 0ull;
        const int buf = t & 1;
        if (t * 64 <= qmax_w) {
            PG8_LAS unsigned char* kb = lds + buf * A_STAGE; PG8_LAS unsigned char* vb = kb + A_KBYTES;
            f32x16 s0, s1;
#pragma unroll
            for (int i = 0; i < 16; ++i) { s0[i] = 0.f; s1[i] = 0.f; }
#pragma unroll
            for (int ks = 0; ks < 8; ++ks) {
                const bf16x8 k0 = *(const PG8_LAS bf16x8*)(kb + r * A_KP + (ks * 16 + kh * 8) * 2);
                const bf16x8 k1 = *(const PG8_LAS bf16x8*)(kb + (32 + r) * A_KP + (ks * 16 + kh * 8) * 2);
                s0 = __builtin_amdgcn_mfma_f32_32x32x16_bf16(k0, qf[ks], s0, 0, 0, 0);
                s1 = __builtin_amdgcn_mfma_f32_32x32x16_bf16(k1, qf[ks], s1, 0, 0, 0);
            }
            const unsigned lo = (unsigned)mw >> (4 * kh), hi = (unsigned)(mw >> 32) >> (4 * kh);
            float mx = -INFINITY;
#pragma unroll
            for (int i = 0; i < 16; ++i) {
                const unsigned bit = 1u << ((i & 3) + 8 * (i >> 2));
                s0[i] = (lo & bit) ? s0[i] * A_SC : -INFINITY; s1[i] = (hi & bit) ? s1[i] * A_SC : -INFINITY;
                mx = fmaxf(mx, fmaxf(s0[i], s1[i]));
            }
            mx = xhalf_max(mx);
            const float m_new = fmaxf(m, mx), m_safe = (m_new == -INFINITY) ? 0.f : m_new;
            const float alpha = __builtin_amdgcn_exp2f(m - m_safe);
            float lsum = 0.f;
#pragma unroll
            for (int i = 0; i < 16; ++i) { s0[i] = __builtin_amdgcn_exp2f(s0[i] - m_safe); s1[i] = __builtin_amdgcn_exp2f(s1[i] - m_safe); lsum += s0[i] + s1[i]; }
            l = l * alpha + lsum; m = m_new;
            if (__ballot(alpha != 1.0f) != 0ull) {
#pragma unroll
                for (int dt = 0; dt < 4; ++dt)
#pragma unroll
                    for (int i = 0; i < 16; ++i) O[dt][i] *= alpha;
            }
            bf16x8 pf[2][2];
#pragma unroll
            for (int sx = 0; sx < 2; ++sx) {
                u32x4 w0, w1;
                w0.x = cvt_pk_bf16(s0[8 * sx], s0[8 * sx + 1]); w0.y = cvt_pk_bf16(s0[8 * sx + 2], s0[8 * sx + 3]); w0.z = cvt_pk_bf16(s0[8 * sx + 4], s0[8 * sx + 5]); w0.w = cvt_pk_bf16(s0[8 * sx + 6], s0[8 * sx + 7]);
                w1.x = cvt_pk_bf16(s1[8 * sx], s1[8 * sx + 1]); w1.y = cvt_pk_bf16(s1[8 * sx + 2], s1[8 * sx + 3]); w1.z = cvt_pk_bf16(s1[8 * sx + 4], s1[8 * sx + 5]); w1.w = cvt_pk_bf16(s1[8 * sx + 6], s1[8 * sx + 7]);
                pf[0][sx] = __builtin_bit_cast(bf16x8, w0); pf[1][sx] = __builtin_bit_cast(bf16x8, w1);
            }
#pragma unroll
            for (int st = 0; st < 2; ++st)
#pragma unroll
                for (int sx = 0; sx < 2; ++sx)
#pragma unroll
                    for (int dt = 0; dt < 4; ++dt) {
                        PG8_LAS unsigned char* a = vb + vlane_off + (st * 32 + 16 * sx) * A_VP + dt * 64;
                        const s16x4 vlo = __builtin_amdgcn_ds_read_tr16_b64_v4i16((PG8_LAS s16x4*)a);
                        const s16x4 vhi = __builtin_amdgcn_ds_read_tr16_b64_v4i16((PG8_LAS s16x4*)(a + 8 * A_VP));
                        const bf16x8 vf = __builtin_shufflevector(vlo, vhi, 0, 1, 2, 3, 4, 5, 6, 7);
                        O[dt] = __builtin_amdgcn_mfma_f32_32x32x16_bf16(vf, pf[st][sx], O[dt], 0, 0, 0);
                    }
        }
        if (more) A_LSTORE(buf ^ 1);
        __syncthreads();
        mw = mw_next;
    }
#undef A_GLOAD
#undef A_LSTORE
    const float inv = 1.0f / xhalf_sum(l);
    bf16_t* orow = CATB + qrow * D + 1024 + head * HD;
#pragma unroll
    for (int dt = 0; dt < 4; ++dt)
#pragma unroll
        for (int a = 0; a < 4; ++a) {
            u32x2 w; w.x = cvt_pk_bf16(O[dt][4 * a] * inv, O[dt][4 * a + 1] * inv); w.y = cvt_pk_bf16(O[dt][4 * a + 2] * inv, O[dt][4 * a + 3] * inv);
            *(u32x2*)(orow + 32 * dt + 8 * a + 4 * kh) = w;
        }
}
__device__ __forceinline__ void attn_phase(const Params& p, PG8_LAS unsigned char* lds) {
    const int G = gridDim.x;
    for (int u = blockIdx.x; u < 256; u += G) { const int qb = 31 - (u >> 3), bn = u & 7; attn_dense_unit(p, lds, bn >> 2, bn & 3, qb); }
    unsigned* ctr = (unsigned*)(p.ws + WS_CTR);
    for (;;) {
        const unsigned idx = wq_next(ctr, lds);
        if (idx >= (unsigned)(MS + LRU_NCHUNK)) break;
        if (idx < (unsigned)MS) sample_row_unit(p, lds, (int)idx); else lru_fixup_unit(p, (int)idx - MS);
    }
}
__device__ __forceinline__ void mid1_phase(const Params& p, PG8_LAS unsigned char* lds) {
    const int G = gridDim.x, c = blockIdx.x;
    constexpr int NA = DB * 8, NB_ = MP / 8, NC_ = LRU_NCHUNK * 8;
    for (int u = c; u < NA; u += G) idx_sample_score_unit(p, u >> 3, u & 7);
    for (int i = 0; i * G < NB_; ++i) { const int sidx = i * G + ((i & 1) ? G - 1 - c : c); __syncthreads(); if (sidx < NB_) idx_prompt_unit(p, lds, NB_ - 1 - sidx); }
    if (MID_DUP == 2 || MID_DUP == 5) for (int i = 0; i * G < NB_; ++i) { const int sidx = i * G + ((i & 1) ? G - 1 - c : c); __syncthreads(); if (sidx < NB_) idx_prompt_unit(p, lds, NB_ - 1 - sidx, MID_DUP == 2); }
    __syncthreads();
    for (int rep = 0; rep < (MID_DUP == 3 ? 2 : 1); ++rep)
        for (int u = c; u < NC_; u += G) lru_local_unit(p, lds, u);
}

__device__ __forceinline__ void prep_phase(const Params& p, PG8_LAS unsigned char* lds) {
    unsigned char* ws = p.ws;
    bf16_t* Wgu1 = (bf16_t*)(ws + WS_WGU1); bf16_t* Wd1 = (bf16_t*)(ws + WS_WD1); bf16_t* Win = (bf16_t*)(ws + WS_WIN); bf16_t* Wout = (bf16_t*)(ws + WS_WOUT);
    bf16_t* Wgu2 = (bf16_t*)(ws + WS_WGU2); bf16_t* Wd2 = (bf16_t*)(ws + WS_WD2); bf16_t* XB = (bf16_t*)(ws + WS_XB);
        PG8_LAS float* tile = (PG8_LAS float*)lds;
        transpose_cvt<1>(p.in[10], D, 2 * DFF, 2 * DFF, Wgu1, tile);
        transpose_cvt<0>(p.in[11], DFF, D, D, Wd1, tile);
        transpose_cvt<0>(p.in[12], D, DIN, DINP, Win, tile);
        transpose_cvt<0>(p.in[20], D, D, D, Wout, tile);
        transpose_cvt<1>(p.in[23], D, 2 * DFF, 2 * DFF, Wgu2, tile);
        transpose_cvt<0>(p.in[24], DFF, D, D, Wd2, tile);
        cvt_x(p.in[0], p.in[1], XB);
        for (int n = 0; n < 8; ++n) { transpose_cvt<0>(p.in[15] + n * 16384, 128, 128, 128, (bf16_t*)(ws + WS_WAT) + n * 16384, tile); transpose_cvt<0>(p.in[17] + n * 16384, 128, 128, 128, (bf16_t*)(ws + WS_WIT) + n * 16384, tile); }
    }

__global__ void __launch_bounds__(NTHREADS, 2) mk_fwd(Params p) {
    extern __shared__ __attribute__((aligned(16))) unsigned char lds_raw[];
    PG8_LAS unsigned char* lds = (PG8_LAS unsigned char*)lds_raw;
    unsigned char* ws = p.ws;
    const int lo = p.ph_lo, hi = p.ph_hi;
    const int G = gridDim.x;
    if (threadIdx.x < 4) ((volatile PG8_LAS unsigned*)(lds + LDS_MISC))[threadIdx.x] = 0u;
    __syncthreads();
    XcdBarrier bar = xcd_barrier_post((unsigned*)(ws + WS_CTL) + (size_t)p.li * XCD_BAR_WORDS, (volatile LAS unsigned*)(lds + LDS_MISC));
#define SEAM(k) do { if (lo <= (k) && (k) + 1 < hi) xcd_barrier(bar); } while (0)
    bf16_t* Wgu1 = (bf16_t*)(ws + WS_WGU1); bf16_t* Wd1 = (bf16_t*)(ws + WS_WD1); bf16_t* Win = (bf16_t*)(ws + WS_WIN); bf16_t* Wout = (bf16_t*)(ws + WS_WOUT);
    bf16_t* Wgu2 = (bf16_t*)(ws + WS_WGU2); bf16_t* Wd2 = (bf16_t*)(ws + WS_WD2);
    bf16_t* XB = (bf16_t*)(ws + WS_XB); bf16_t* H = (bf16_t*)(ws + WS_H); float* T = (float*)(ws + WS_T); float* X1 = (float*)(ws + WS_X1); float* X2 = (float*)(ws + WS_X2);
    bf16_t* CATB = (bf16_t*)(ws + WS_CATB); float* PS = (float*)(ws + WS_PS);
#define IN(k) (lo <= (k) && (k) < hi)
    if (IN(0)) { prep_phase(p, lds); if (REP_T > 1) { __syncthreads(); prep_phase(p, lds); } }
    SEAM(0);
    if (IN(1)) {
        pg8::Gemm g{XB, Wgu1, MPAD, 2 * DFF, D}; pg8::StaticOrder S; S.init(MPAD, 2 * DFF, G, (int)blockIdx.x, D);
        EpiSwiGLU E{H};
        pg8::gemm_phase<EpiSwiGLU, pg8::StaticOrder, true, true>(lds, g, S, E); if (REP_G > 1) { pg8::gemm_phase<EpiSwiGLU, pg8::StaticOrder, true, true>(lds, g, S, E); }
    }
    SEAM(1);
    if (IN(2)) {
        pg8::Gemm g{H, Wd1, MPAD, D, DFF}; SplitOrder S; S.init(D, DFF, G, (int)blockIdx.x);
        EpiResidSplit E{p.in[0], T, PS, 0.5f};
        pg8::gemm_phase<EpiResidSplit, SplitOrder, true, true>(lds, g, S, E); if (REP_G > 1) { pg8::gemm_phase<EpiResidSplit, SplitOrder, true, true>(lds, g, S, E); }
    }
    SEAM(2);
    if (IN(3)) { ln_phase(T, p.in[8], p.in[9], X1, XB, PS, DFF / 256, p.in[1], 0.5f); if (REP_T > 1) ln_phase(T, p.in[8], p.in[9], X1, XB, PS, DFF / 256, p.in[1], 0.5f); }
    SEAM(3);
    if (IN(4)) {
        pg8::Gemm g{XB, Win, MPAD, DINP, D}; pg8::StaticOrder S; S.init(MPAD, DINP, G, (int)blockIdx.x, D);
        EpiWin E{(float*)(ws + WS_XR), (float*)(ws + WS_GG), (bf16_t*)(ws + WS_QB), (bf16_t*)(ws + WS_KB), (bf16_t*)(ws + WS_VB), (float*)(ws + WS_QI), (bf16_t*)(ws + WS_KIH), (bf16_t*)(ws + WS_KIL), (float*)(ws + WS_WI), p.out};
        pg8::gemm_phase<EpiWin, pg8::StaticOrder, true, true>(lds, g, S, E); if (REP_G > 1) { pg8::gemm_phase<EpiWin, pg8::StaticOrder, true, true>(lds, g, S, E); }
    }
    SEAM(4);
    if (IN(5)) mid1_phase(p, lds);
    SEAM(5);
    if (IN(6)) attn_phase(p, lds);
    SEAM(6);
    if (IN(7)) {
        pg8::Gemm g{CATB, Wout, MPAD, D, D}; SplitOrder S; S.init(D, D, G, (int)blockIdx.x);
        EpiResidSplit E{X1, T, PS, 1.0f};
        pg8::gemm_phase<EpiResidSplit, SplitOrder, true, true>(lds, g, S, E); if (REP_G > 1) { pg8::gemm_phase<EpiResidSplit, SplitOrder, true, true>(lds, g, S, E); }
    }
    SEAM(7);
    if (IN(8)) { ln_phase(T, p.in[21], p.in[22], X2, XB, PS, D / 256, X1 + (size_t)MP * D, 1.0f); if (REP_T > 1) ln_phase(T, p.in[21], p.in[22], X2, XB, PS, D / 256, X1 + (size_t)MP * D, 1.0f); }
    SEAM(8);
    if (IN(9)) {
        pg8::Gemm g{XB, Wgu2, MPAD, 2 * DFF, D}; pg8::StaticOrder S; S.init(MPAD, 2 * DFF, G, (int)blockIdx.x, D);
        EpiSwiGLU E{H};
        pg8::gemm_phase<EpiSwiGLU, pg8::StaticOrder, true, true>(lds, g, S, E); if (REP_G > 1) { pg8::gemm_phase<EpiSwiGLU, pg8::StaticOrder, true, true>(lds, g, S, E); }
    }
    SEAM(9);
    if (IN(10)) {
        pg8::Gemm g{H, Wd2, MPAD, D, DFF}; SplitOrder S; S.init(D, DFF, G, (int)blockIdx.x);
        EpiResidSplit E{X2, T, PS, 0.5f};
        pg8::gemm_phase<EpiResidSplit, SplitOrder, true, true>(lds, g, S, E); if (REP_G > 1) { pg8::gemm_phase<EpiResidSplit, SplitOrder, true, true>(lds, g, S, E); }
    }
    SEAM(10);
    if (IN(11)) { ln_phase(T, p.in[25], p.in[26], p.out + O_YP, nullptr, PS, DFF / 256, X2 + (size_t)MP * D, 0.5f); if (REP_T > 1) ln_phase(T, p.in[25], p.in[26], p.out + O_YP, nullptr, PS, DFF / 256, X2 + (size_t)MP * D, 0.5f); }
#undef IN
#undef SEAM
}

}

extern "C" void kernel_launch(void* const* d_in, const int* in_sizes, int n_in, void* d_out, int out_size, void* d_ws, size_t ws_size, hipStream_t stream) {
    static int grid = 0;
    if (grid == 0) {
        if (n_in != 27 || ws_size < WS_END2) { grid = -1; return; }
        int dev = 0, cus = 0;
        if (hipGetDevice(&dev) != hipSuccess || hipDeviceGetAttribute(&cus, hipDeviceAttributeMultiprocessorCount, dev) != hipSuccess) { grid = -1; return; }
        if (hipFuncSetAttribute((const void*)mk_fwd, hipFuncAttributeMaxDynamicSharedMemorySize, LDS_BYTES) != hipSuccess) { grid = -1; return; }
        (void)hipGetLastError();
        grid = cus;
    }
    if (grid < 0) return;
    float* out = (float*)d_out;
    unsigned char* ws = (unsigned char*)d_ws;

    (void)hipMemsetAsync(ws + WS_CTL, 0, CTL_BYTES, stream);
    Params p{};
    for (int i = 0; i < 27; ++i) p.in[i] = (const float*)d_in[i];
    p.out = out; p.ws = ws;
    int nli = 0;
    auto run = [&](int lo, int hi) { p.ph_lo = lo; p.ph_hi = hi; p.li = nli++; hipLaunchKernelGGL(mk_fwd, dim3(grid), dim3(NTHREADS), LDS_BYTES, stream, p); };
    run(0, 12);
}
```

Measured before the change: 1.912 ms.

## Defer LN writeback into residual epilogues, overlap weight conversion, faster top-k and LRU math

The LN phases now store only per-row mean/rstd for prompt rows and skip writing the normalized X1/X2. The following residual GEMM epilogue re-normalizes T in place from those stats, which removes a full fp32 write and read of the activations. Weight transpose/conversion is split so that most matrices are converted by idle blocks in the tails of earlier GEMM phases, and the transpose itself is software-pipelined with 128-deep K tiles. Other changes: the mid phase moves to an atomic work queue, top-k selection counts with inline-asm compares and writelane mask assembly, and the LRU gate math uses fast exp2/rcp intrinsics with a polynomial expm1, which slightly changes numerics. The deferred LN also relies on T still holding the pre-LN values when the later epilogue runs.

Result: faster. 1.796 ms (-6.0%).

```diff
diff --git a/kernel.hip b/kernel.hip
--- a/kernel.hip
+++ b/kernel.hip
@@ -281,9 +281,14 @@
 constexpr size_t WS_END = WS_VB + al256((size_t)MPAD * 512 * 2);
 constexpr size_t WS_PS = WS_END;
 constexpr size_t WS_END2 = WS_PS + al256((size_t)21 * MS * D * 4);
+constexpr size_t WS_ST = WS_END2;
+constexpr size_t WS_END3 = WS_ST + al256((size_t)2 * MP * 2 * 4);
 constexpr size_t WS_CTR = WS_CTL + 32768;
 
 constexpr int NWAVES = 8, NTHREADS = 512;
+#ifndef REP_6
+#define REP_6 1
+#endif
 #ifndef MID_DUP
 #define MID_DUP 0
 #endif
@@ -426,21 +431,42 @@
 };
 struct EpiResidSplit {
     static constexpr bool PERM = false, AFTER_DRAIN = false;
-    const float* X; float* T; float* PS; float s;
+    const float* X; float* T; float* PS; float s; const float* ST; const float* gn; const float* bn;
     __device__ __forceinline__ void operator()(const f32x4 (&acc)[2][2][4][2], const pg8::Unit& u, int wr, int wc, int fr, int fq) const {
         const int col0 = u.pn * 256 + wc * 32 + 4 * fq;
         if (u.aux < 0) {
             const int row0 = u.pm * 256 + wr * 64 + fr;
-#pragma unroll
-            for (int ai = 0; ai < 2; ++ai)
-#pragma unroll
-                for (int m = 0; m < 4; ++m) {
-                    const size_t off = (size_t)(row0 + ai * 128 + m * 16) * D + col0;
-#pragma unroll
-                    for (int bj = 0; bj < 2; ++bj)
-#pragma unroll
-                        for (int n = 0; n < 2; ++n) { const f32x4 xv = *(const f32x4*)(X + off + bj * 128 + n * 16); *(f32x4*)(T + off + bj * 128 + n * 16) = xv * ALPHA + acc[ai][bj][m][n] * s; }
-                }
+            if (ST == nullptr) {
+#pragma unroll
+                for (int ai = 0; ai < 2; ++ai)
+#pragma unroll
+                    for (int m = 0; m < 4; ++m) {
+                        const size_t off = (size_t)(row0 + ai * 128 + m * 16) * D + col0;
+#pragma unroll
+                        for (int bj = 0; bj < 2; ++bj)
+#pragma unroll
+                            for (int n = 0; n < 2; ++n) { const f32x4 xv = *(const f32x4*)(X + off + bj * 128 + n * 16); *(f32x4*)(T + off + bj * 128 + n * 16) = xv * ALPHA + acc[ai][bj][m][n] * s; }
+                    }
+            } else {
+                f32x4 gv[2][2], bv[2][2];
+#pragma unroll
+                for (int bj = 0; bj < 2; ++bj)
+#pragma unroll
+                    for (int n = 0; n < 2; ++n) { gv[bj][n] = *(const f32x4*)(gn + col0 + bj * 128 + n * 16); bv[bj][n] = *(const f32x4*)(bn + col0 + bj * 128 + n * 16); }
+#pragma unroll
+                for (int ai = 0; ai < 2; ++ai)
+#pragma unroll
+                    for (int m = 0; m < 4; ++m) {
+                        const int row = row0 + ai * 128 + m * 16;
+                        const size_t off = (size_t)row * D + col0;
+                        const float mean = ST[2 * row], rstd = ST[2 * row + 1];
+#pragma unroll
+                        for (int bj = 0; bj < 2; ++bj)
+#pragma unroll
+                            for (int n = 0; n < 2; ++n) { const f32x4 tv = *(const f32x4*)(T + off + bj * 128 + n * 16); const f32x4 xv = (tv - mean) * rstd * gv[bj][n] + bv[bj][n];
+                                *(f32x4*)(T + off + bj * 128 + n * 16) = xv * ALPHA + acc[ai][bj][m][n] * s; }
+                    }
+            }
         } else {
             float* slab = PS + (size_t)u.aux * MS * D;
 #pragma unroll
@@ -456,25 +482,41 @@
 };
 
 template <int MODE>
-__device__ __forceinline__ void transpose_cvt(const float* __restrict__ W, int K, int N, int Npad, bf16_t* __restrict__ Wt, PG8_LAS float* tile) {
-    const int tid = fresh_tid(), ntn = Npad / 64, ntk = K / 64, ntiles = ntn * ntk;
-    for (int t = blockIdx.x; t < ntiles; t += gridDim.x) {
-        const int tn = t % ntn, tk = t / ntn, n0 = tn * 64, k0 = tk * 64;
-        int s0;
-        if (MODE == 1) { const int tile256 = n0 >> 8, j = n0 & 255; s0 = (j < 128) ? tile256 * 128 + j : DFF + tile256 * 128 + (j - 128); } else s0 = n0;
-#pragma unroll
-        for (int i = 0; i < 8; ++i) {
-            const int e = tid + 512 * i, k = e >> 6, n = e & 63;
-            tile[k * 65 + n] = (MODE == 1 || s0 + n < N) ? W[(size_t)(k0 + k) * N + s0 + n] : 0.f;
-        }
+__device__ __forceinline__ void transpose_cvt(const float* __restrict__ W, int K, int N, int Npad, bf16_t* __restrict__ Wt, PG8_LAS float* tile, int wid, int nw) {
+    const int tid = fresh_tid(), ntn = Npad / 64, ntk = K / 128, ntiles = ntn * ntk;
+    const int lk = tid >> 4, ln4 = (tid & 15) * 4;
+    f32x4 v[4];
+    auto src0 = [&](int t) { const int n0 = (t % ntn) * 64; if (MODE == 1) { const int t256 = n0 >> 8, j = n0 & 255; return (j < 128) ? t256 * 128 + j : DFF + t256 * 128 + (j - 128); } return n0; };
+    auto gload = [&](int t) {
+        const int k0 = (t / ntn) * 128, s0 = src0(t);
+#pragma unroll
+        for (int i = 0; i < 4; ++i) {
+            const float* q = W + (size_t)(k0 + lk + 32 * i) * N + s0 + ln4;
+            if (MODE == 1 || s0 + ln4 + 3 < N) v[i] = *(const f32x4*)q;
+            else { v[i] = (f32x4){0.f, 0.f, 0.f, 0.f}; for (int e = 0; e < 4; ++e) if (s0 + ln4 + e < N) v[i][e] = q[e]; }
+        }
+    };
+    int t = wid;
+    if (t < ntiles) gload(t);
+    for (; t < ntiles; t += nw) {
+#pragma unroll
+        for (int i = 0; i < 4; ++i)
+#pragma unroll
+            for (int e = 0; e < 4; ++e) tile[(lk + 32 * i) * 65 + ln4 + e] = v[i][e];
+        const int tn = t + nw;
+        if (tn < ntiles) gload(tn);
         __syncthreads();
         {
-            const int n = tid >> 3, kq = (tid & 7) * 8;
-            float v[8];
-#pragma unroll
-            for (int j = 0; j < 8; ++j) v[j] = tile[(kq + j) * 65 + n];
-            u32x4 w; w.x = cvt_pk_bf16(v[0], v[1]); w.y = cvt_pk_bf16(v[2], v[3]); w.z = cvt_pk_bf16(v[4], v[5]); w.w = cvt_pk_bf16(v[6], v[7]);
-            *(u32x4*)(Wt + (size_t)(n0 + n) * K + k0 + kq) = w;
+            const int n0 = (t % ntn) * 64, k0 = (t / ntn) * 128;
+            const int n = tid >> 3, kq = (tid & 7) * 16;
+#pragma unroll
+            for (int h = 0; h < 2; ++h) {
+                float x[8];
+#pragma unroll
+                for (int j = 0; j < 8; ++j) x[j] = tile[(kq + 8 * h + j) * 65 + n];
+                u32x4 w; w.x = cvt_pk_bf16(x[0], x[1]); w.y = cvt_pk_bf16(x[2], x[3]); w.z = cvt_pk_bf16(x[4], x[5]); w.w = cvt_pk_bf16(x[6], x[7]);
+                *(u32x4*)(Wt + (size_t)(n0 + n) * K + k0 + kq + 8 * h) = w;
+            }
         }
         __syncthreads();
     }
@@ -490,7 +532,7 @@
     }
 }
 __device__ __forceinline__ void ln_phase(const float* __restrict__ T, const float* __restrict__ g, const float* __restrict__ b, float* __restrict__ Xo, bf16_t* __restrict__ Xb,
-                                         const float* __restrict__ PS, int npiece, const float* __restrict__ Xs, float sres) {
+                                         const float* __restrict__ PS, int npiece, const float* __restrict__ Xs, float sres, float* __restrict__ ST) {
     const int tid_ = fresh_tid(), lane = tid_ & 63, wave = tid_ >> 6;
     for (int row = blockIdx.x * NWAVES + wave; row < MT; row += gridDim.x * NWAVES) {
         f32x4 v[8]; float s = 0.f;
@@ -522,11 +564,12 @@
 #pragma unroll
         for (int o = 32; o >= 1; o >>= 1) q += __shfl_xor(q, o);
         const float rstd = rsqrtf(q * (1.0f / D) + LN_EPS);
+        if (ST && row < MP && lane == 0) { ST[2 * row] = mean; ST[2 * row + 1] = rstd; }
         const float* gq = g; const float* bq = b; asm volatile("" : "+s"(gq), "+s"(bq));
 #pragma unroll
         for (int i = 0; i < 8; ++i) {
             const f32x4 o = (v[i] - mean) * rstd * *(const f32x4*)(gq + lane * 4 + 256 * i) + *(const f32x4*)(bq + lane * 4 + 256 * i);
-            if (Xo) *(f32x4*)(Xo + (size_t)row * D + lane * 4 + 256 * i) = o;
+            if (Xo && (ST == nullptr || row >= MP)) *(f32x4*)(Xo + (size_t)row * D + lane * 4 + 256 * i) = o;
             if (Xb) { u32x2 w; w.x = cvt_pk_bf16(o[0], o[1]); w.y = cvt_pk_bf16(o[2], o[3]); *(u32x2*)(Xb + (size_t)row * D + lane * 4 + 256 * i) = w; }
         }
     }
@@ -603,10 +646,14 @@
             for (int i = 0; i < 16; ++i) {
                 const int lr = mt * 32 + crow(i, hh);
                 const float xc = XCF[lr * 128 + col];
-                const float rg = sigmoidf_(acc_a[i] + bac), ig = sigmoidf_(acc_i[i] + bic);
-                const float log_a = -8.0f * rg * sp;
-                AA[lr * 128 + col] = expf(log_a);
-                UU[lr * 128 + col] = sqrtf(-expm1f(2.0f * log_a)) * ig * xc;
+                const float rg = __builtin_amdgcn_rcpf(1.0f + __builtin_amdgcn_exp2f(-1.4426950408889634f * (acc_a[i] + bac)));
+                const float ig = __builtin_amdgcn_rcpf(1.0f + __builtin_amdgcn_exp2f(-1.4426950408889634f * (acc_i[i] + bic)));
+                const float log_a = -8.0f * rg * sp, x = 2.0f * log_a;
+                float om;
+                if (x > -0.25f) { float q = 1.0f / 720.0f; q = q * x + 1.0f / 120.0f; q = q * x + 1.0f / 24.0f; q = q * x + 1.0f / 6.0f; q = q * x + 0.5f; q = q * x + 1.0f; om = -x * q; }
+                else om = -expm1f(x);
+                AA[lr * 128 + col] = __builtin_amdgcn_exp2f(1.4426950408889634f * log_a);
+                UU[lr * 128 + col] = __builtin_amdgcn_sqrtf(om) * ig * xc;
             }
         }
         __syncthreads();
@@ -736,7 +783,17 @@
         s[e] = t;
     }
 }
-template <int NJ>
+
+#define wlane2(vlo, vhi, m, j) asm volatile("s_nop 3\n\tv_writelane_b32 %0, %2, %4\n\tv_writelane_b32 %1, %3, %4" : "+v"(vlo), "+v"(vhi) : "s"((unsigned)(m)), "s"((unsigned)((m) >> 32)), "n"(j))
+__device__ __forceinline__ int count8_ge(unsigned a0, unsigned a1, unsigned a2, unsigned a3, unsigned a4, unsigned a5, unsigned a6, unsigned a7, unsigned cand) {
+    unsigned long long m0, m1, m2, m3, m4, m5, m6, m7;
+    asm volatile("v_cmp_ge_u32_e64 %0, %8, %16\n\tv_cmp_ge_u32_e64 %1, %9, %16\n\tv_cmp_ge_u32_e64 %2, %10, %16\n\tv_cmp_ge_u32_e64 %3, %11, %16\n\t"
+                 "v_cmp_ge_u32_e64 %4, %12, %16\n\tv_cmp_ge_u32_e64 %5, %13, %16\n\tv_cmp_ge_u32_e64 %6, %14, %16\n\tv_cmp_ge_u32_e64 %7, %15, %16\n\ts_nop 3"
+                 : "=&s"(m0), "=&s"(m1), "=&s"(m2), "=&s"(m3), "=&s"(m4), "=&s"(m5), "=&s"(m6), "=&s"(m7)
+                 : "v"(a0), "v"(a1), "v"(a2), "v"(a3), "v"(a4), "v"(a5), "v"(a6), "v"(a7), "v"(cand));
+    return (__popcll(m0) + __popcll(m1)) + (__popcll(m2) + __popcll(m3)) + ((__popcll(m4) + __popcll(m5)) + (__popcll(m6) + __popcll(m7)));
+}
+template <int NJ, int BITLO = 0>
 __device__ __forceinline__ void select_row(const PG8_LAS float* sc, int n, int lane, unsigned long long* bm_row) {
     constexpr int NG = (NJ + 7) / 8;
     unsigned v[NJ];
@@ -747,14 +804,11 @@
     unsigned T = 1u; int need = 1 << 30;
     if (n > TOPK) {
         unsigned prefix = 0u; bool exact = false;
-        for (int bit = 31; bit >= 0; --bit) {
+        for (int bit = 31; bit >= BITLO; --bit) {
             const unsigned cand = prefix | (1u << bit);
             int cnt = 0;
 #pragma unroll
-            for (int g = 0; g < NG; ++g) if (g < ng) {
-#pragma unroll
-                for (int jj = 0; jj < 8; ++jj) if (g * 8 + jj < NJ) cnt += __popcll(__ballot(v[g * 8 + jj] >= cand));
-            }
+            for (int g = 0; g < NG; ++g) if (g < ng) cnt += count8_ge(v[g * 8], v[g * 8 + 1], v[g * 8 + 2], v[g * 8 + 3], v[g * 8 + 4], v[g * 8 + 5], v[g * 8 + 6], v[g * 8 + 7], cand);
             if (cnt >= TOPK) prefix = cand;
             if (cnt == TOPK) { exact = true; break; }
         }
@@ -769,16 +823,27 @@
             need = TOPK - cgt;
         }
     }
-    int base_eq = 0; unsigned long long mymask = 0ull;
-#pragma unroll
-    for (int j = 0; j < NJ; ++j) if (j < nj) {
-        const bool gt = v[j] > T, eq = v[j] == T;
-        const unsigned long long eqm = __ballot(eq);
-        const bool s = gt || (eq && (base_eq + mbcnt64(eqm)) < need);
-        const unsigned long long sm = __ballot(s);
-        base_eq += __popcll(eqm);
-        if (lane == j) mymask = sm;
-    }
+    unsigned mlo = 0u, mhi = 0u;
+    if (need >= (1 << 29)) {
+#pragma unroll
+        for (int g = 0; g < NG; ++g) if (g < ng) {
+#pragma unroll
+            for (int jj = 0; jj < 8; ++jj) { const int j = g * 8 + jj; const unsigned long long sm = __ballot(v[j] >= T);
+                wlane2(mlo, mhi, sm, j); }
+        }
+    } else {
+        int base_eq = 0;
+#pragma unroll
+        for (int j = 0; j < NJ; ++j) if (j < nj) {
+            const bool gt = v[j] > T, eq = v[j] == T;
+            const unsigned long long eqm = __ballot(eq);
+            const bool s = gt || (eq && (base_eq + mbcnt64(eqm)) < need);
+            const unsigned long long sm = __ballot(s);
+            base_eq += __popcll(eqm);
+            wlane2(mlo, mhi, sm, j);
+        }
+    }
+    const unsigned long long mymask = ((unsigned long long)mhi << 32) | mlo;
     bm_row[lane] = mymask;
 }
 __device__ __forceinline__ void select_row_wg(const PG8_LAS float* sc, int n, PG8_LAS int* sel, volatile PG8_LAS int* red) {
@@ -855,7 +920,7 @@
         if (r < DS) { out0[NPAST + r] = s[0]; out0[SCS_LD + NPAST + r] = s[1]; }
     }
 }
-__device__ __forceinline__ void idx_prompt_unit(const Params& p, PG8_LAS unsigned char* lds, int s, bool do_select = true) {
+__device__ __forceinline__ void idx_prompt_unit(const Params& p, PG8_LAS unsigned char* lds, int s, int mode = 1) {
     const int tid_ = fresh_tid(), lane = tid_ & 63, wave = __builtin_amdgcn_readfirstlane(tid_ >> 6), r = lane & 31, kh = lane >> 5;
     unsigned char* ws = p.ws;
     const float* QI = (const float*)(ws + WS_QI); const float* WI = (const float*)(ws + WS_WI); unsigned long long* BM = (unsigned long long*)(ws + WS_BM);
@@ -875,7 +940,9 @@
         sc[(4 + 2 * kh) * SCP_LD + col] = sb[0]; sc[(5 + 2 * kh) * SCP_LD + col] = sb[1];
     }
     __syncthreads();
-    if (do_select) select_row<64>(sc + wave * SCP_LD, q0 + wave + 1, lane, BM + (size_t)(grow0 + wave) * 64);
+    if (mode == 1) select_row<64>(sc + wave * SCP_LD, q0 + wave + 1, lane, BM + (size_t)(grow0 + wave) * 64);
+    if (mode == 2) select_row<64>(sc + wave * SCP_LD, q0 + wave + 1, lane, (unsigned long long*)(ws + WS_SEL) + (size_t)(grow0 + wave) * 64);
+    if (mode == 3) select_row<64, 24>(sc + wave * SCP_LD, q0 + wave + 1, lane, (unsigned long long*)(ws + WS_SEL) + (size_t)(grow0 + wave) * 64);
 }
 __device__ __forceinline__ unsigned wq_next(unsigned* ctr, PG8_LAS unsigned char* lds) {
     volatile PG8_LAS unsigned* slot = (volatile PG8_LAS unsigned*)(lds + LDS_MISC + 64);
@@ -1071,10 +1138,10 @@
             *(u32x2*)(orow + 32 * dt + 8 * a + 4 * kh) = w;
         }
 }
-__device__ __forceinline__ void attn_phase(const Params& p, PG8_LAS unsigned char* lds) {
+__device__ __forceinline__ void attn_phase(const Params& p, PG8_LAS unsigned char* lds, int ctr_off = 0) {
     const int G = gridDim.x;
     for (int u = blockIdx.x; u < 256; u += G) { const int qb = 31 - (u >> 3), bn = u & 7; attn_dense_unit(p, lds, bn >> 2, bn & 3, qb); }
-    unsigned* ctr = (unsigned*)(p.ws + WS_CTR);
+    unsigned* ctr = (unsigned*)(p.ws + WS_CTR) + ctr_off;
     for (;;) {
         const unsigned idx = wq_next(ctr, lds);
         if (idx >= (unsigned)(MS + LRU_NCHUNK)) break;
@@ -1082,30 +1149,43 @@
     }
 }
 __device__ __forceinline__ void mid1_phase(const Params& p, PG8_LAS unsigned char* lds) {
-    const int G = gridDim.x, c = blockIdx.x;
-    constexpr int NA = DB * 8, NB_ = MP / 8, NC_ = LRU_NCHUNK * 8;
-    for (int u = c; u < NA; u += G) idx_sample_score_unit(p, u >> 3, u & 7);
-    for (int i = 0; i * G < NB_; ++i) { const int sidx = i * G + ((i & 1) ? G - 1 - c : c); __syncthreads(); if (sidx < NB_) idx_prompt_unit(p, lds, NB_ - 1 - sidx); }
-    if (MID_DUP == 2 || MID_DUP == 5) for (int i = 0; i * G < NB_; ++i) { const int sidx = i * G + ((i & 1) ? G - 1 - c : c); __syncthreads(); if (sidx < NB_) idx_prompt_unit(p, lds, NB_ - 1 - sidx, MID_DUP == 2); }
-    __syncthreads();
-    for (int rep = 0; rep < (MID_DUP == 3 ? 2 : 1); ++rep)
-        for (int u = c; u < NC_; u += G) lru_local_unit(p, lds, u);
+    unsigned* ctr = (unsigned*)(p.ws + WS_CTR) + 64;
+    constexpr unsigned NA = DB * 8, NB_ = MP / 8, NC_ = LRU_NCHUNK * 8;
+    for (;;) {
+        const unsigned idx = wq_next(ctr, lds);
+        constexpr unsigned XA_ = (MID_DUP == 1) ? NA : 0u, XB_ = (MID_DUP >= 6) ? NB_ : 0u, XC_ = (MID_DUP == 3) ? NC_ : 0u;
+        if (idx >= NA + XA_ + NB_ + XB_ + NC_ + XC_) break;
+        if (idx < NA + XA_) { const unsigned u = idx % NA; idx_sample_score_unit(p, (int)(u >> 3), (int)(u & 7)); }
+        else if (idx < NA + XA_ + NB_) idx_prompt_unit(p, lds, (int)(NB_ - 1 - (idx - NA - XA_)));
+        else if (idx < NA + XA_ + NB_ + XB_) idx_prompt_unit(p, lds, (int)(NB_ - 1 - (idx - NA - XA_ - NB_)), MID_DUP == 6 ? 2 : (MID_DUP == 7 ? 3 : 0));
+        else lru_local_unit(p, lds, (int)((idx - NA - XA_ - NB_ - XB_) % NC_));
+    }
 }
 
 __device__ __forceinline__ void prep_phase(const Params& p, PG8_LAS unsigned char* lds) {
     unsigned char* ws = p.ws;
     bf16_t* Wgu1 = (bf16_t*)(ws + WS_WGU1); bf16_t* Wd1 = (bf16_t*)(ws + WS_WD1); bf16_t* Win = (bf16_t*)(ws + WS_WIN); bf16_t* Wout = (bf16_t*)(ws + WS_WOUT);
     bf16_t* Wgu2 = (bf16_t*)(ws + WS_WGU2); bf16_t* Wd2 = (bf16_t*)(ws + WS_WD2); bf16_t* XB = (bf16_t*)(ws + WS_XB);
-        PG8_LAS float* tile = (PG8_LAS float*)lds;
-        transpose_cvt<1>(p.in[10], D, 2 * DFF, 2 * DFF, Wgu1, tile);
-        transpose_cvt<0>(p.in[11], DFF, D, D, Wd1, tile);
-        transpose_cvt<0>(p.in[12], D, DIN, DINP, Win, tile);
-        transpose_cvt<0>(p.in[20], D, D, D, Wout, tile);
-        transpose_cvt<1>(p.in[23], D, 2 * DFF, 2 * DFF, Wgu2, tile);
-        transpose_cvt<0>(p.in[24], DFF, D, D, Wd2, tile);
-        cvt_x(p.in[0], p.in[1], XB);
-        for (int n = 0; n < 8; ++n) { transpose_cvt<0>(p.in[15] + n * 16384, 128, 128, 128, (bf16_t*)(ws + WS_WAT) + n * 16384, tile); transpose_cvt<0>(p.in[17] + n * 16384, 128, 128, 128, (bf16_t*)(ws + WS_WIT) + n * 16384, tile); }
-    }
+    PG8_LAS float* tile = (PG8_LAS float*)lds;
+    const int wid = blockIdx.x, nw = gridDim.x;
+    transpose_cvt<1>(p.in[10], D, 2 * DFF, 2 * DFF, Wgu1, tile, wid, nw);
+    cvt_x(p.in[0], p.in[1], XB);
+    for (int n = 0; n < 8; ++n) { transpose_cvt<0>(p.in[15] + n * 16384, 128, 128, 128, (bf16_t*)(ws + WS_WAT) + n * 16384, tile, wid, nw); transpose_cvt<0>(p.in[17] + n * 16384, 128, 128, 128, (bf16_t*)(ws + WS_WIT) + n * 16384, tile, wid, nw); }
+    (void)Wd1; (void)Win; (void)Wout; (void)Wgu2; (void)Wd2;
+}
+__device__ __forceinline__ void tail_cvt(const Params& p, PG8_LAS unsigned char* lds, int which, int nunits) {
+    const int G = gridDim.x, c = blockIdx.x, full = nunits / G, rem = nunits - full * G;
+    if (rem != 0 && c < rem) return;
+    const int wid = (rem == 0) ? c : c - rem, nw = (rem == 0) ? G : G - rem;
+    unsigned char* ws = p.ws; PG8_LAS float* tile = (PG8_LAS float*)lds;
+    __syncthreads();
+    if (which == 0) {
+        transpose_cvt<0>(p.in[11], DFF, D, D, (bf16_t*)(ws + WS_WD1), tile, wid, nw);
+        transpose_cvt<0>(p.in[12], D, DIN, DINP, (bf16_t*)(ws + WS_WIN), tile, wid, nw);
+        transpose_cvt<0>(p.in[20], D, D, D, (bf16_t*)(ws + WS_WOUT), tile, wid, nw);
+    } else if (which == 1) transpose_cvt<1>(p.in[23], D, 2 * DFF, 2 * DFF, (bf16_t*)(ws + WS_WGU2), tile, wid, nw);
+    else transpose_cvt<0>(p.in[24], DFF, D, D, (bf16_t*)(ws + WS_WD2), tile, wid, nw);
+}
 
 __global__ void __launch_bounds__(NTHREADS, 2) mk_fwd(Params p) {
     extern __shared__ __attribute__((aligned(16))) unsigned char lds_raw[];
@@ -1120,55 +1200,58 @@
     bf16_t* Wgu1 = (bf16_t*)(ws + WS_WGU1); bf16_t* Wd1 = (bf16_t*)(ws + WS_WD1); bf16_t* Win = (bf16_t*)(ws + WS_WIN); bf16_t* Wout = (bf16_t*)(ws + WS_WOUT);
     bf16_t* Wgu2 = (bf16_t*)(ws + WS_WGU2); bf16_t* Wd2 = (bf16_t*)(ws + WS_WD2);
     bf16_t* XB = (bf16_t*)(ws + WS_XB); bf16_t* H = (bf16_t*)(ws + WS_H); float* T = (float*)(ws + WS_T); float* X1 = (float*)(ws + WS_X1); float* X2 = (float*)(ws + WS_X2);
-    bf16_t* CATB = (bf16_t*)(ws + WS_CATB); float* PS = (float*)(ws + WS_PS);
+    bf16_t* CATB = (bf16_t*)(ws + WS_CATB); float* PS = (float*)(ws + WS_PS); float* ST1 = (float*)(ws + WS_ST); float* ST2 = ST1 + 2 * MP;
 #define IN(k) (lo <= (k) && (k) < hi)
-    if (IN(0)) { prep_phase(p, lds); if (REP_T > 1) { __syncthreads(); prep_phase(p, lds); } }
+    if (IN(0)) prep_phase(p, lds);
     SEAM(0);
     if (IN(1)) {
         pg8::Gemm g{XB, Wgu1, MPAD, 2 * DFF, D}; pg8::StaticOrder S; S.init(MPAD, 2 * DFF, G, (int)blockIdx.x, D);
         EpiSwiGLU E{H};
-        pg8::gemm_phase<EpiSwiGLU, pg8::StaticOrder, true, true>(lds, g, S, E); if (REP_G > 1) { pg8::gemm_phase<EpiSwiGLU, pg8::StaticOrder, true, true>(lds, g, S, E); }
+        pg8::gemm_phase<EpiSwiGLU, pg8::StaticOrder, true, true>(lds, g, S, E);
+        tail_cvt(p, lds, 0, (MPAD / 256) * (2 * DFF / 256));
     }
     SEAM(1);
     if (IN(2)) {
         pg8::Gemm g{H, Wd1, MPAD, D, DFF}; SplitOrder S; S.init(D, DFF, G, (int)blockIdx.x);
-        EpiResidSplit E{p.in[0], T, PS, 0.5f};
-        pg8::gemm_phase<EpiResidSplit, SplitOrder, true, true>(lds, g, S, E); if (REP_G > 1) { pg8::gemm_phase<EpiResidSplit, SplitOrder, true, true>(lds, g, S, E); }
+        EpiResidSplit E{p.in[0], T, PS, 0.5f, nullptr, nullptr, nullptr};
+        pg8::gemm_phase<EpiResidSplit, SplitOrder, true, true>(lds, g, S, E);
     }
     SEAM(2);
-    if (IN(3)) { ln_phase(T, p.in[8], p.in[9], X1, XB, PS, DFF / 256, p.in[1], 0.5f); if (REP_T > 1) ln_phase(T, p.in[8], p.in[9], X1, XB, PS, DFF / 256, p.in[1], 0.5f); }
+    if (IN(3)) ln_phase(T, p.in[8], p.in[9], X1, XB, PS, DFF / 256, p.in[1], 0.5f, ST1);
     SEAM(3);
     if (IN(4)) {
         pg8::Gemm g{XB, Win, MPAD, DINP, D}; pg8::StaticOrder S; S.init(MPAD, DINP, G, (int)blockIdx.x, D);
         EpiWin E{(float*)(ws + WS_XR), (float*)(ws + WS_GG), (bf16_t*)(ws + WS_QB), (bf16_t*)(ws + WS_KB), (bf16_t*)(ws + WS_VB), (float*)(ws + WS_QI), (bf16_t*)(ws + WS_KIH), (bf16_t*)(ws + WS_KIL), (float*)(ws + WS_WI), p.out};
-        pg8::gemm_phase<EpiWin, pg8::StaticOrder, true, true>(lds, g, S, E); if (REP_G > 1) { pg8::gemm_phase<EpiWin, pg8::StaticOrder, true, true>(lds, g, S, E); }
+        pg8::gemm_phase<EpiWin, pg8::StaticOrder, true, true>(lds, g, S, E);
+        tail_cvt(p, lds, 1, (MPAD / 256) * (DINP / 256));
     }
     SEAM(4);
     if (IN(5)) mid1_phase(p, lds);
     SEAM(5);
-    if (IN(6)) attn_phase(p, lds);
+    if (IN(6)) { attn_phase(p, lds); if (REP_6 > 1) { __syncthreads(); attn_phase(p, lds, 128); } }
     SEAM(6);
     if (IN(7)) {
         pg8::Gemm g{CATB, Wout, MPAD, D, D}; SplitOrder S; S.init(D, D, G, (int)blockIdx.x);
-        EpiResidSplit E{X1, T, PS, 1.0f};
-        pg8::gemm_phase<EpiResidSplit, SplitOrder, true, true>(lds, g, S, E); if (REP_G > 1) { pg8::gemm_phase<EpiResidSplit, SplitOrder, true, true>(lds, g, S, E); }
+        EpiResidSplit E{nullptr, T, PS, 1.0f, ST1, p.in[8], p.in[9]};
+        pg8::gemm_phase<EpiResidSplit, SplitOrder, true, true>(lds, g, S, E);
     }
     SEAM(7);
-    if (IN(8)) { ln_phase(T, p.in[21], p.in[22], X2, XB, PS, D / 256, X1 + (size_t)MP * D, 1.0f); if (REP_T > 1) ln_phase(T, p.in[21], p.in[22], X2, XB, PS, D / 256, X1 + (size_t)MP * D, 1.0f); }
+    if (IN(8)) ln_phase(T, p.in[21], p.in[22], X2, XB, PS, D / 256, X1 + (size_t)MP * D, 1.0f, ST2);
     SEAM(8);
     if (IN(9)) {
         pg8::Gemm g{XB, Wgu2, MPAD, 2 * DFF, D}; pg8::StaticOrder S; S.init(MPAD, 2 * DFF, G, (int)blockIdx.x, D);
         EpiSwiGLU E{H};
-        pg8::gemm_phase<EpiSwiGLU, pg8::StaticOrder, true, true>(lds, g, S, E); if (REP_G > 1) { pg8::gemm_phase<EpiSwiGLU, pg8::StaticOrder, true, true>(lds, g, S, E); }
+        pg8::gemm_phase<EpiSwiGLU, pg8::StaticOrder, true, true>(lds, g, S, E);
+        tail_cvt(p, lds, 2, (MPAD / 256) * (2 * DFF / 256));
     }
     SEAM(9);
     if (IN(10)) {
         pg8::Gemm g{H, Wd2, MPAD, D, DFF}; SplitOrder S; S.init(D, DFF, G, (int)blockIdx.x);
-        EpiResidSplit E{X2, T, PS, 0.5f};
-        pg8::gemm_phase<EpiResidSplit, SplitOrder, true, true>(lds, g, S, E); if (REP_G > 1) { pg8::gemm_phase<EpiResidSplit, SplitOrder, true, true>(lds, g, S, E); }
+        EpiResidSplit E{nullptr, T, PS, 0.5f, ST2, p.in[21], p.in[22]};
+        pg8::gemm_phase<EpiResidSplit, SplitOrder, true, true>(lds, g, S, E);
     }
     SEAM(10);
-    if (IN(11)) { ln_phase(T, p.in[25], p.in[26], p.out + O_YP, nullptr, PS, DFF / 256, X2 + (size_t)MP * D, 0.5f); if (REP_T > 1) ln_phase(T, p.in[25], p.in[26], p.out + O_YP, nullptr, PS, DFF / 256, X2 + (size_t)MP * D, 0.5f); }
+    if (IN(11)) ln_phase(T, p.in[25], p.in[26], p.out + O_YP, nullptr, PS, DFF / 256, X2 + (size_t)MP * D, 0.5f, nullptr);
 #undef IN
 #undef SEAM
 }
@@ -1178,7 +1261,7 @@
 extern "C" void kernel_launch(void* const* d_in, const int* in_sizes, int n_in, void* d_out, int out_size, void* d_ws, size_t ws_size, hipStream_t stream) {
     static int grid = 0;
     if (grid == 0) {
-        if (n_in != 27 || ws_size < WS_END2) { grid = -1; return; }
+        if (n_in != 27 || ws_size < WS_END3) { grid = -1; return; }
         int dev = 0, cus = 0;
         if (hipGetDevice(&dev) != hipSuccess || hipDeviceGetAttribute(&cus, hipDeviceAttributeMultiprocessorCount, dev) != hipSuccess) { grid = -1; return; }
         if (hipFuncSetAttribute((const void*)mk_fwd, hipFuncAttributeMaxDynamicSharedMemorySize, LDS_BYTES) != hipSuccess) { grid = -1; return; }
```
